# Performance work log

Measured on AMD Instinct MI355X. Metric: run time of the kernel, lower is better.

Reference implementation:

```python
"""Hybrid interleaved diffusion / flow-matching backbone over latent tokens with a context prefix.

Inputs:  x (BATCH, SEQ, D_MODEL) noisy latent tokens on a grid of width GRID_W,
         c (BATCH, D_MODEL) conditioning vector, ctx (BATCH, CTX_LEN, D_MODEL) context tokens,
         c_ctx (D_MODEL,) learned modulation vector for context tokens, plus per-layer weights.
Output:  (BATCH, SEQ, D_MODEL) latent stream after DEPTH layers.
Layer l uses token mixer (l mod 4): 0 windowed GQA with sinks, 1 QK-normed GQA with 2-D axial rotary,
2 multi-head latent attention, 3 differential attention; each followed by a top-4-of-32 clamped-SwiGLU MoE.
Post-norm DeepNorm residuals x <- LN(alpha*x + gate*sublayer(modulate(x))).
"""
import math
import jax, jax.numpy as jnp
from jax import lax

D_MODEL = 1024
BATCH = 8
SEQ = 2048
DEPTH = 4

GRID_W = 64
CTX_LEN = 256
BLOCK = 128
N_MIXERS = 4
ROPE_BASE = 10000.0
NORM_EPS = 1e-6
LN_EPS = 1e-5
NEG_INF = -1e30
ADA_SCALE = 0.5
WIN_HEADS = 16
WIN_KV_HEADS = 4
WIN_HD = 64
WINDOW = 128
AXG_HEADS = 8
AXG_KV_HEADS = 2
AXG_HD = 128
MLA_HEADS = 16
MLA_Q_LORA = 384
MLA_KV_LORA = 256
MLA_NOPE = 64
MLA_ROPE = 32
MLA_V = 64
DIFF_HEADS = 8
DIFF_HD = 64
N_EXPERTS = 32
TOP_K = 4
EXPERT_FF = 1024
SWIGLU_ALPHA = 1.702
SWIGLU_LIMIT = 7.0
DN_ALPHA = (2 * DEPTH) ** 0.25
DN_BETA = (8 * DEPTH) ** -0.25
N_WIN = (DEPTH + 3) // 4
N_AXG = (DEPTH + 2) // 4
N_MLA = (DEPTH + 1) // 4
N_DIFF = DEPTH // 4


def _layernorm(x, g, b):
    xf = x.astype(jnp.float32)
    mu = jnp.mean(xf, axis=-1, keepdims=True)
    var = jnp.mean(jnp.square(xf - mu), axis=-1, keepdims=True)
    return ((xf - mu) * lax.rsqrt(var + LN_EPS)).astype(x.dtype) * g + b


def _rmsnorm(x, g):
    xf = x.astype(jnp.float32)
    return (xf * lax.rsqrt(jnp.mean(xf * xf, axis=-1, keepdims=True) + NORM_EPS)).astype(x.dtype) * g


def _axial_rope(row, col, dr):
    nf = dr // 4
    inv = ROPE_BASE ** (-jnp.arange(nf, dtype=jnp.float32) / nf)
    ang = jnp.stack([row[:, None] * inv, col[:, None] * inv], axis=1)
    return jnp.cos(ang), jnp.sin(ang)


def _apply_rope(x, tab):
    cos, sin = tab
    nf = x.shape[-1] // 4
    xr = x.reshape(*x.shape[:-1], 2, 2, nf)
    x1, x2 = xr[..., 0, :], xr[..., 1, :]
    shape = (cos.shape[0],) + (1,) * (x.ndim - 3) + cos.shape[1:]
    c = cos.reshape(shape).astype(x.dtype)
    s = sin.reshape(shape).astype(x.dtype)
    return jnp.stack([x1 * c - x2 * s, x1 * s + x2 * c], axis=-2).reshape(x.shape)


def _probs(q, k, scale, mask=None, sink=None):
    s = jnp.einsum('...qhgd,...khd->...hgqk', q, k).astype(jnp.float32) * scale
    if mask is not None:
        s = jnp.where(mask, s, NEG_INF)
    if sink is not None:
        col = jnp.broadcast_to(sink.astype(jnp.float32)[:, :, None, None], s.shape[:-1] + (1,))
        return jax.nn.softmax(jnp.concatenate([s, col], axis=-1), axis=-1)[..., :-1]
    return jax.nn.softmax(s, axis=-1)


def _attend_out(p, v):
    return jnp.einsum('...hgqk,...khd->...qhgd', p.astype(v.dtype), v)


def _sweep(fn, q):
    b_, s_ = q.shape[:2]
    nb = s_ // BLOCK
    qb = jnp.moveaxis(q.reshape(b_, nb, BLOCK, *q.shape[2:]), 1, 0)
    out = lax.map(fn, (jnp.arange(nb), qb))
    return jnp.moveaxis(out, 0, 1).reshape(b_, s_, *out.shape[3:])


def _window_mixer(h, hc, wqkv, bqkv, sink, wo, bo, rope, ctx_out):
    b_, s_, _ = h.shape
    g_ = WIN_HEADS // WIN_KV_HEADS
    nq, nk = WIN_HEADS * WIN_HD, WIN_KV_HEADS * WIN_HD

    def proj(t):
        qkv = t @ wqkv + bqkv
        q = qkv[..., :nq].reshape(*t.shape[:2], WIN_KV_HEADS, g_, WIN_HD)
        k = qkv[..., nq:nq + nk].reshape(*t.shape[:2], WIN_KV_HEADS, WIN_HD)
        v = qkv[..., nq + nk:].reshape(*t.shape[:2], WIN_KV_HEADS, WIN_HD)
        return q, k, v

    q, k, v = proj(h)
    qc, kc, vc = proj(hc)
    q, k = _apply_rope(q, rope), _apply_rope(k, rope)
    scale = WIN_HD ** -0.5
    sink_g = sink.reshape(WIN_KV_HEADS, g_)
    band = BLOCK + 2 * WINDOW
    pad = ((0, 0), (WINDOW, WINDOW), (0, 0), (0, 0))
    kp, vp = jnp.pad(k, pad), jnp.pad(v, pad)
    kj = jnp.arange(band)[None, :]
    in_window = jnp.abs(jnp.arange(BLOCK)[:, None] + WINDOW - kj) <= WINDOW
    ctx_valid = jnp.ones((BLOCK, hc.shape[1]), dtype=bool)

    def block(args):
        idx, qb = args
        start = idx * BLOCK
        kb = lax.dynamic_slice_in_dim(kp, start, band, axis=1)
        vb = lax.dynamic_slice_in_dim(vp, start, band, axis=1)
        kpos = start - WINDOW + kj
        valid = in_window & (kpos >= 0) & (kpos < s_)
        mask = jnp.concatenate([ctx_valid, valid], axis=1)
        p = _probs(qb, jnp.concatenate([kc, kb], axis=1), scale, mask, sink_g)
        return _attend_out(p, jnp.concatenate([vc, vb], axis=1))

    y = _sweep(block, q).reshape(b_, s_, nq) @ wo + bo
    yc = None
    if ctx_out:
        oc = _attend_out(_probs(qc, kc, scale, sink=sink_g), vc)
        yc = oc.reshape(*hc.shape[:2], nq) @ wo + bo
    return y, yc


def _axial_gqa_mixer(h, hc, wqkv, q_norm, k_norm, wo, rope, ctx_out):
    b_, s_, _ = h.shape
    g_ = AXG_HEADS // AXG_KV_HEADS
    nq, nk = AXG_HEADS * AXG_HD, AXG_KV_HEADS * AXG_HD

    def proj(t):
        qkv = t @ wqkv
        q = qkv[..., :nq].reshape(*t.shape[:2], AXG_KV_HEADS, g_, AXG_HD)
        k = qkv[..., nq:nq + nk].reshape(*t.shape[:2], AXG_KV_HEADS, AXG_HD)
        v = qkv[..., nq + nk:].reshape(*t.shape[:2], AXG_KV_HEADS, AXG_HD)
        return _rmsnorm(q, q_norm), _rmsnorm(k, k_norm), v

    q, k, v = proj(h)
    qc, kc, vc = proj(hc)
    q, k = _apply_rope(q, rope), _apply_rope(k, rope)
    scale = AXG_HD ** -0.5
    k_all = jnp.concatenate([kc, k], axis=1)
    v_all = jnp.concatenate([vc, v], axis=1)
    y = _sweep(lambda a: _attend_out(_probs(a[1], k_all, scale), v_all), q).reshape(b_, s_, nq) @ wo
    yc = None
    if ctx_out:
        yc = _attend_out(_probs(qc, kc, scale), vc).reshape(*hc.shape[:2], nq) @ wo
    return y, yc


def _mla_mixer(h, hc, wq_a, q_norm, wq_b, wkv_a, kv_norm, wkv_b, wo, rope, ctx_out):
    b_, s_, _ = h.shape

    def proj(t, rope_tab):
        cq = _rmsnorm(t @ wq_a, q_norm)
        q = (cq @ wq_b).reshape(*t.shape[:2], MLA_HEADS, MLA_NOPE + MLA_ROPE)
        q_nope, q_pe = q[..., :MLA_NOPE], q[..., MLA_NOPE:]
        kv_a = t @ wkv_a
        ckv = _rmsnorm(kv_a[..., :MLA_KV_LORA], kv_norm)
        k_pe = kv_a[..., None, MLA_KV_LORA:]
        kv = (ckv @ wkv_b).reshape(*t.shape[:2], MLA_HEADS, MLA_NOPE + MLA_V)
        k_nope, v = kv[..., :MLA_NOPE], kv[..., MLA_NOPE:]
        if rope_tab is not None:
            q_pe, k_pe = _apply_rope(q_pe, rope_tab), _apply_rope(k_pe, rope_tab)
        q = jnp.concatenate([q_nope, q_pe], axis=-1)[:, :, :, None, :]
        k = jnp.concatenate([k_nope, jnp.broadcast_to(k_pe, k_nope.shape[:-1] + (MLA_ROPE,))], axis=-1)
        return q, k, v

    q, k, v = proj(h, rope)
    qc, kc, vc = proj(hc, None)
    scale = (MLA_NOPE + MLA_ROPE) ** -0.5
    k_all = jnp.concatenate([kc, k], axis=1)
    v_all = jnp.concatenate([vc, v], axis=1)
    nv = MLA_HEADS * MLA_V
    y = _sweep(lambda a: _attend_out(_probs(a[1], k_all, scale), v_all), q).reshape(b_, s_, nv) @ wo
    yc = None
    if ctx_out:
        yc = _attend_out(_probs(qc, kc, scale), vc).reshape(*hc.shape[:2], nv) @ wo
    return y, yc


def _diff_mixer(h, hc, wqkv, lam_p, subln, wo, rope, lambda_init, ctx_out):
    b_, s_, _ = h.shape
    nq = DIFF_HEADS * 2 * DIFF_HD

    def proj(t, rope_tab):
        qkv = t @ wqkv
        q = qkv[..., :nq].reshape(*t.shape[:2], 2 * DIFF_HEADS, DIFF_HD)
        k = qkv[..., nq:2 * nq].reshape(*t.shape[:2], 2 * DIFF_HEADS, DIFF_HD)
        v = qkv[..., 2 * nq:].reshape(*t.shape[:2], DIFF_HEADS, 2 * DIFF_HD)
        if rope_tab is not None:
            q, k = _apply_rope(q, rope_tab), _apply_rope(k, rope_tab)
        return q[..., None, :], k, v

    q, k, v = proj(h, rope)
    qc, kc, vc = proj(hc, None)
    lp = lam_p.astype(jnp.float32)
    lam = jnp.exp(jnp.sum(lp[0] * lp[1])) - jnp.exp(jnp.sum(lp[2] * lp[3])) + lambda_init
    scale = DIFF_HD ** -0.5

    def attend(qb, k_all, v_all):
        p = _probs(qb, k_all, scale)
        p = p.reshape(*p.shape[:-4], DIFF_HEADS, 2, *p.shape[-2:])
        pd = p[..., 0, :, :] - lam * p[..., 1, :, :]
        o = jnp.einsum('...hqk,...khd->...qhd', pd.astype(v_all.dtype), v_all)
        return _rmsnorm(o, subln) * (1.0 - lambda_init)

    k_all = jnp.concatenate([kc, k], axis=1)
    v_all = jnp.concatenate([vc, v], axis=1)
    y = _sweep(lambda a: attend(a[1], k_all, v_all), q).reshape(b_, s_, nq) @ wo
    yc = None
    if ctx_out:
        yc = attend(qc, kc, vc).reshape(*hc.shape[:2], nq) @ wo
    return y, yc


def _clamped_swiglu(u):
    g = jnp.minimum(u[..., ::2], SWIGLU_LIMIT)
    lin = jnp.clip(u[..., 1::2], -SWIGLU_LIMIT, SWIGLU_LIMIT)
    return g * jax.nn.sigmoid(SWIGLU_ALPHA * g) * (lin + 1.0)


def _moe(t, rw, rb, w_in, b_in, w_out, b_out):
    logits = (t @ rw).astype(jnp.float32) + rb.astype(jnp.float32)
    top_v, top_i = lax.top_k(logits, TOP_K)
    gates = jax.nn.softmax(top_v, axis=-1)
    combine = jnp.einsum('tk,tke->te', gates, jax.nn.one_hot(top_i, N_EXPERTS, dtype=jnp.float32)).astype(t.dtype)
    out = jnp.zeros_like(t)
    for e in range(N_EXPERTS):
        u = t @ w_in[e] + b_in[e]
        out = out + combine[:, e:e + 1] * (_clamped_swiglu(u) @ w_out[e] + b_out[e])
    return out


def setup_inputs(seed: int = 0) -> dict:
    key = jax.random.key(seed)
    keys = iter(jax.random.split(key, 64))
    f32 = jnp.float32
    D = D_MODEL

    def nrm(shape, std):
        return jax.random.normal(next(keys), shape, f32) * std

    def gain(shape):
        return 1.0 + nrm(shape, 0.02)

    def vscale(n_qk, n_v):
        return jnp.concatenate([jnp.ones((n_qk,), f32), jnp.full((n_v,), DN_BETA, f32)])

    win_qk = (WIN_HEADS + WIN_KV_HEADS) * WIN_HD
    win_v = WIN_KV_HEADS * WIN_HD
    axg_qk = (AXG_HEADS + AXG_KV_HEADS) * AXG_HD
    axg_v = AXG_KV_HEADS * AXG_HD
    diff_qk = 2 * 2 * DIFF_HEADS * DIFF_HD
    diff_v = DIFF_HEADS * 2 * DIFF_HD
    return {
        'x': nrm((BATCH, SEQ, D), 1.0),
        'c': nrm((BATCH, D), 1.0),
        'ctx': nrm((BATCH, CTX_LEN, D), 1.0),
        'c_ctx': nrm((D,), 1.0),
        'ada_w': nrm((DEPTH, D, 6 * D), ADA_SCALE * D ** -0.5),
        'ada_b': nrm((DEPTH, 6 * D), 0.02),
        'ln1_g': gain((DEPTH, D)),
        'ln1_b': nrm((DEPTH, D), 0.02),
        'ln2_g': gain((DEPTH, D)),
        'ln2_b': nrm((DEPTH, D), 0.02),
        'win_wqkv': nrm((N_WIN, D, win_qk + win_v), D ** -0.5) * vscale(win_qk, win_v),
        'win_bqkv': nrm((N_WIN, win_qk + win_v), 0.02),
        'win_sink': nrm((N_WIN, WIN_HEADS), 0.5),
        'win_wo': nrm((N_WIN, WIN_HEADS * WIN_HD, D), DN_BETA * (WIN_HEADS * WIN_HD) ** -0.5),
        'win_bo': nrm((N_WIN, D), 0.02),
        'axg_wqkv': nrm((N_AXG, D, axg_qk + axg_v), D ** -0.5) * vscale(axg_qk, axg_v),
        'axg_q_norm': gain((N_AXG, AXG_HD)),
        'axg_k_norm': gain((N_AXG, AXG_HD)),
        'axg_wo': nrm((N_AXG, AXG_HEADS * AXG_HD, D), DN_BETA * (AXG_HEADS * AXG_HD) ** -0.5),
        'mla_wq_a': nrm((N_MLA, D, MLA_Q_LORA), D ** -0.5),
        'mla_q_norm': gain((N_MLA, MLA_Q_LORA)),
        'mla_wq_b': nrm((N_MLA, MLA_Q_LORA, MLA_HEADS * (MLA_NOPE + MLA_ROPE)), MLA_Q_LORA ** -0.5),
        'mla_wkv_a': nrm((N_MLA, D, MLA_KV_LORA + MLA_ROPE), D ** -0.5),
        'mla_kv_norm': gain((N_MLA, MLA_KV_LORA)),
        'mla_wkv_b': nrm((N_MLA, MLA_KV_LORA, MLA_HEADS * (MLA_NOPE + MLA_V)), MLA_KV_LORA ** -0.5)
                     * jnp.tile(vscale(MLA_NOPE, MLA_V), MLA_HEADS),
        'mla_wo': nrm((N_MLA, MLA_HEADS * MLA_V, D), DN_BETA * (MLA_HEADS * MLA_V) ** -0.5),
        'diff_wqkv': nrm((N_DIFF, D, diff_qk + diff_v), D ** -0.5) * vscale(diff_qk, diff_v),
        'diff_lambda': nrm((N_DIFF, 4, DIFF_HD), 0.1),
        'diff_subln': gain((N_DIFF, 2 * DIFF_HD)),
        'diff_wo': nrm((N_DIFF, diff_v, D), DN_BETA * diff_v ** -0.5),
        'moe_router_w': nrm((DEPTH, D, N_EXPERTS), D ** -0.5),
        'moe_router_b': nrm((DEPTH, N_EXPERTS), 0.01),
        'moe_w_in': nrm((DEPTH, N_EXPERTS, D, 2 * EXPERT_FF), DN_BETA * D ** -0.5),
        'moe_b_in': nrm((DEPTH, N_EXPERTS, 2 * EXPERT_FF), 0.02),
        'moe_w_out': nrm((DEPTH, N_EXPERTS, EXPERT_FF, D), DN_BETA * EXPERT_FF ** -0.5),
        'moe_b_out': nrm((DEPTH, N_EXPERTS, D), 0.02),
    }


def reference(x, c, ctx, c_ctx, ada_w, ada_b, ln1_g, ln1_b, ln2_g, ln2_b,
              win_wqkv, win_bqkv, win_sink, win_wo, win_bo,
              axg_wqkv, axg_q_norm, axg_k_norm, axg_wo,
              mla_wq_a, mla_q_norm, mla_wq_b, mla_wkv_a, mla_kv_norm, mla_wkv_b, mla_wo,
              diff_wqkv, diff_lambda, diff_subln, diff_wo,
              moe_router_w, moe_router_b, moe_w_in, moe_b_in, moe_w_out, moe_b_out):
    b_, s_, d_ = x.shape
    rows = s_ // GRID_W
    r_idx, c_idx = jnp.meshgrid(jnp.arange(rows), jnp.arange(GRID_W), indexing='ij')
    row = r_idx.reshape(-1).astype(jnp.float32)
    col = c_idx.reshape(-1).astype(jnp.float32)
    rope_64 = _axial_rope(row, col, WIN_HD)
    rope_128 = _axial_rope(row, col, AXG_HD)
    rope_mla = _axial_rope(row, col, MLA_ROPE)
    rope_diff = _axial_rope(row, col, DIFF_HD)
    silu_c = jax.nn.silu(c)
    silu_cc = jax.nn.silu(c_ctx)
    moe_args = (moe_router_w, moe_router_b, moe_w_in, moe_b_in, moe_w_out, moe_b_out)

    for l in range(DEPTH):
        last = l == DEPTH - 1
        kind, j = l % N_MIXERS, l // N_MIXERS
        mod = (silu_c @ ada_w[l] + ada_b[l])[:, None, :]
        modc = silu_cc @ ada_w[l] + ada_b[l]
        sh1, sc1, g1, sh2, sc2, g2 = jnp.split(mod, 6, axis=-1)
        csh1, csc1, cg1, csh2, csc2, cg2 = jnp.split(modc, 6, axis=-1)
        h = x * (1.0 + sc1) + sh1
        hc = ctx * (1.0 + csc1) + csh1
        if kind == 0:
            y, yc = _window_mixer(h, hc, win_wqkv[j], win_bqkv[j], win_sink[j], win_wo[j], win_bo[j],
                                  rope_64, not last)
        elif kind == 1:
            y, yc = _axial_gqa_mixer(h, hc, axg_wqkv[j], axg_q_norm[j], axg_k_norm[j], axg_wo[j],
                                     rope_128, not last)
        elif kind == 2:
            y, yc = _mla_mixer(h, hc, mla_wq_a[j], mla_q_norm[j], mla_wq_b[j], mla_wkv_a[j],
                               mla_kv_norm[j], mla_wkv_b[j], mla_wo[j], rope_mla, not last)
        else:
            y, yc = _diff_mixer(h, hc, diff_wqkv[j], diff_lambda[j], diff_subln[j], diff_wo[j],
                                rope_diff, 0.8 - 0.6 * math.exp(-0.3 * l), not last)
        x = _layernorm(DN_ALPHA * x + g1 * y, ln1_g[l], ln1_b[l])
        h = x * (1.0 + sc2) + sh2
        mw = tuple(a[l] for a in moe_args)
        if last:
            y = _moe(h.reshape(-1, d_), *mw).reshape(x.shape)
        else:
            ctx = _layernorm(DN_ALPHA * ctx + cg1 * yc, ln1_g[l], ln1_b[l])
            hc = ctx * (1.0 + csc2) + csh2
            n_ctx = hc.shape[0] * hc.shape[1]
            out = _moe(jnp.concatenate([hc.reshape(-1, d_), h.reshape(-1, d_)], axis=0), *mw)
            ctx = _layernorm(DN_ALPHA * ctx + cg2 * out[:n_ctx].reshape(ctx.shape), ln2_g[l], ln2_b[l])
            y = out[n_ctx:].reshape(x.shape)
        x = _layernorm(DN_ALPHA * x + g2 * y, ln2_g[l], ln2_b[l])
    return x
```

## Files before the change

### kernel.hip

```cpp
#include <hip/hip_runtime.h>
#include <cstdio>
#include <cstdint>

#ifndef MK_PER_PHASE
#define MK_PER_PHASE 0
#endif

#define DI __device__ __forceinline__
#define GAS __attribute__((address_space(1)))
#define LAS __attribute__((address_space(3)))
typedef unsigned short bf16_t;
typedef short bf16x8 __attribute__((ext_vector_type(8)));
typedef float f32x2 __attribute__((ext_vector_type(2)));
typedef float f32x4 __attribute__((ext_vector_type(4)));
typedef float f32x16 __attribute__((ext_vector_type(16)));
typedef unsigned u32x2 __attribute__((ext_vector_type(2)));
typedef unsigned u32x4 __attribute__((ext_vector_type(4)));
typedef __bf16 bfv2 __attribute__((ext_vector_type(2)));

DI unsigned pk2(float lo, float hi) { f32x2 v = {lo, hi}; return __builtin_bit_cast(unsigned, __builtin_convertvector(v, bfv2)); }
DI float bf_lo(unsigned w) { return __uint_as_float(w << 16); }
DI float bf_hi(unsigned w) { return __uint_as_float(w & 0xffff0000u); }
DI float bf2f(bf16_t h) { return __uint_as_float((unsigned)h << 16); }
DI bf16_t f2bf(float f) { return (bf16_t)(pk2(f, 0.f) & 0xffffu); }
DI float shx(float v, int m, int lane) { return __int_as_float(__builtin_amdgcn_ds_bpermute((lane ^ m) << 2, __float_as_int(v))); }
DI float wave_sum(float v, int lane) {
#pragma unroll
    for (int o = 1; o < 64; o <<= 1) v += shx(v, o, lane);
    return v;
}

constexpr int NB = 8, SEQ = 2048, CTXL = 256, DM = 1024, DEPTH = 4;
constexpr int NCTX = NB * CTXL;
constexpr int NT = NCTX + NB * SEQ;
constexpr int NKEY = CTXL + SEQ;
constexpr int NEXP = 32, FF = 1024, CAP = NT;
constexpr int MAXT = 320;
constexpr float DN_ALPHA = 1.681792830507429f;
constexpr float LN_EPS = 1e-5f, NORM_EPS = 1e-6f;
constexpr float LOG2E = 1.4426950408889634f;

constexpr size_t MiB = 1u << 20;
constexpr size_t WS_CTL = 0, CTL_BYTES = 1 * MiB;
constexpr size_t WS_MOD = 1 * MiB;
constexpr size_t WS_ROPE = 2 * MiB;
constexpr size_t WS_WSMALL = 4 * MiB;
constexpr size_t OFF_WQKV0 = 0, OFF_WO0 = 3 * MiB, OFF_WQKV1 = 5 * MiB, OFF_WO1 = 8 * MiB, OFF_WA = 10 * MiB, OFF_WQB = 12 * MiB,
                 OFF_WKVB = 14 * MiB, OFF_WO2 = 15 * MiB, OFF_WQKV3 = 17 * MiB, OFF_WO3 = 23 * MiB;
constexpr size_t WS_WIN = 32 * MiB;
constexpr size_t WS_WOUT = WS_WIN + 512 * MiB;
constexpr size_t WS_X = WS_WOUT + 256 * MiB;
constexpr size_t WS_H = WS_X + 72 * MiB;
constexpr size_t WS_RAW = WS_H + 36 * MiB;
constexpr size_t WS_CQ = WS_RAW + 108 * MiB;
constexpr size_t WS_CKV = WS_CQ + 14 * MiB;
constexpr size_t WS_KPE = WS_CKV + 9 * MiB;
constexpr size_t WS_Q2 = WS_KPE + 2 * MiB;
constexpr size_t WS_KV2 = WS_Q2 + 54 * MiB;
constexpr size_t WS_KF = WS_KV2 + 72 * MiB;
constexpr size_t WS_VT = WS_KF + 54 * MiB;
constexpr size_t WS_O = WS_VT + 36 * MiB;
constexpr size_t WS_Y = WS_O + 36 * MiB;
constexpr size_t WS_LIST = WS_Y + 72 * MiB;
constexpr size_t WS_GATE = WS_LIST + 3 * MiB;
constexpr size_t WS_POS = WS_GATE + 1 * MiB;
constexpr size_t WS_GS = WS_POS + 1 * MiB;
constexpr size_t WS_HS = WS_GS + 1 * MiB;
constexpr size_t WS_ACT = WS_HS + 160 * MiB;
constexpr size_t WS_YS = WS_ACT + 160 * MiB;
constexpr size_t WS_END = WS_YS + 160 * MiB;
constexpr int CW_CNT = 64;
constexpr int CW_BAR = 4096;

constexpr int RT16 = 0, RT32 = RT16 + 2 * 2048 * 2 * 16, RT8 = RT32 + 2 * 2048 * 2 * 32, RT_END = RT8 + 2 * 2048 * 2 * 8;

constexpr int RING_BYTES = 131072;
constexpr int MISC_OFF = RING_BYTES;
constexpr int LDS_BYTES = 147456;
constexpr int MW_TP = 64, MW_CP = 128, MW_TEXP = 192, MW_PTR = 512;

namespace pg8 {
constexpr int BM = 256, BK = 64, HALF = 128, HTB = HALF * BK * 2, STAGE_BYTES = 8 * HTB;
__host__ __device__ __forceinline__ int lds_byte(int r, int c) { const int st = (r >> 4) * 2 + (c >> 5), rr = r & 15, cc = c & 31, ob = rr * 64 + cc * 2; return st * 1024 + (ob ^ (((ob >> 9) & 1) << 5)); }
__host__ __device__ __forceinline__ void stage_rc(int b, int& R, int& C) { const int st = b / 1024, sb = b % 1024, swz = sb ^ (((sb >> 9) & 1) << 5); R = (st >> 1) * 16 + swz / 64; C = (st & 1) * 32 + (swz % 64) / 2; }
__host__ __device__ __forceinline__ int perm32(int rho) { const int n = rho >> 4, i = rho & 15; return 8 * (i >> 2) + 4 * n + (i & 3); }

struct Unit { const char* a; const char* b; int r0, c0, aux; };

template <class Epi, class Sched>
__device__ __forceinline__ void gemm_phase(LAS unsigned char* lds, const int tid, const int K, const Sched& S, const Epi& E) {
    const int wid = __builtin_amdgcn_readfirstlane(tid >> 6), lane = tid & 63, wr = wid >> 2, wc = wid & 3, fr = lane & 15, fq = lane >> 4;
    const int nt = K / BK;
    unsigned voffA[2], voffB[2];
#pragma unroll
    for (int i = 0; i < 2; ++i) { int R, C; stage_rc(tid * 16 + i * 8192, R, C); const int Rb = Epi::PERM ? ((R & ~31) + perm32(R & 31)) : R;
        voffA[i] = (unsigned)(R * K + C) * 2u; voffB[i] = (unsigned)(Rb * K + C) * 2u; }
    const size_t kstep = (size_t)(BK * 2);
    const size_t hstep = (size_t)HALF * K * 2;
    const unsigned ldsw = (unsigned)wid * 1024u;
    const int aoff = lds_byte(wr * 64 + fr, fq * 8), boff = lds_byte(wc * 32 + fr, fq * 8);
#define PG8_SA(b, h) (((b) * 2 + (h)) * HTB)
#define PG8_SB(b, h) ((4 + (b) * 2 + (h)) * HTB)
#define PG8_STAGE(bufoff, gbase, voff) do { _Pragma("unroll") for (int _i = 0; _i < 2; ++_i) \
        __builtin_amdgcn_global_load_lds((const unsigned*)((const char*)(gbase) + (voff)[_i]), (LAS unsigned*)(lds + (bufoff) + ldsw + _i * 8192), 16, 0, 0); } while (0)
#define PG8_LDA(dst, b, h) do { _Pragma("unroll") for (int m = 0; m < 4; ++m) _Pragma("unroll") for (int k = 0; k < 2; ++k) dst[m][k] = *(const LAS bf16x8*)(lds + PG8_SA(b, h) + aoff + m * 2048 + k * 1024); } while (0)
#define PG8_LDB(dst, b, h) do { _Pragma("unroll") for (int n = 0; n < 2; ++n) _Pragma("unroll") for (int k = 0; k < 2; ++k) dst[n][k] = *(const LAS bf16x8*)(lds + PG8_SB(b, h) + boff + n * 2048 + k * 1024); } while (0)
#define PG8_MMA(ai, bj, At, Bt) do { __builtin_amdgcn_s_setprio(1); _Pragma("unroll") for (int m = 0; m < 4; ++m) _Pragma("unroll") for (int n = 0; n < 2; ++n) _Pragma("unroll") for (int k = 0; k < 2; ++k) \
        acc[ai][bj][m][n] = __builtin_amdgcn_mfma_f32_16x16x32_bf16(Bt[n][k], At[m][k], acc[ai][bj][m][n], 0, 0, 0); __builtin_amdgcn_s_setprio(0); } while (0)
#define PG8_WAIT_V(n) asm volatile("s_waitcnt vmcnt(" #n ")" ::: "memory")
#define PG8_WAIT_L(n) asm volatile("s_waitcnt lgkmcnt(" #n ")" ::: "memory")
#define PG8_BAR __builtin_amdgcn_s_barrier()
#define PG8_SCHED __builtin_amdgcn_sched_barrier(0)
    Unit cur, nxt; int ui = 0;
    if (!S.next(0, cur)) return;
    f32x4 acc[2][2][4][2];
#pragma unroll
    for (int a = 0; a < 2; ++a)
#pragma unroll
        for (int b = 0; b < 2; ++b)
#pragma unroll
            for (int m = 0; m < 4; ++m)
#pragma unroll
                for (int n = 0; n < 2; ++n) acc[a][b][m][n] = (f32x4){0.f, 0.f, 0.f, 0.f};
    bf16x8 At[4][2], B0[2][2], B1[2][2];
    const char* cA = cur.a; const char* cB = cur.b;
    PG8_STAGE(PG8_SB(0, 0), cB, voffB); PG8_STAGE(PG8_SB(0, 1), cB + hstep, voffB); PG8_STAGE(PG8_SA(0, 0), cA, voffA); PG8_STAGE(PG8_SA(0, 1), cA + hstep, voffA);
    if (wr == 1) PG8_BAR;
    PG8_WAIT_V(2); PG8_BAR;
    PG8_STAGE(PG8_SB(1, 0), cB + kstep, voffB); PG8_STAGE(PG8_SA(1, 0), cA + kstep, voffA); PG8_STAGE(PG8_SB(1, 1), cB + hstep + kstep, voffB);
    PG8_WAIT_V(6); PG8_BAR;
    for (;;) {
        const bool has_next = S.next(ui + 1, nxt);
        const char* nA = has_next ? nxt.a : cA; const char* nB = has_next ? nxt.b : cB;
        for (int t = 0; t < nt; t += 2) {
            const bool last = (t == nt - 2);
            const char* a1 = cA + (size_t)(t + 1) * kstep;
            const char* a2 = last ? nA : cA + (size_t)(t + 2) * kstep; const char* b2 = last ? nB : cB + (size_t)(t + 2) * kstep;
            const char* a3 = a2 + kstep; const char* b3 = b2 + kstep;
            PG8_LDB(B0, 0, 0); PG8_LDB(B1, 0, 1); PG8_SCHED; PG8_LDA(At, 0, 0); PG8_STAGE(PG8_SA(1, 1), a1 + hstep, voffA);
            PG8_WAIT_V(8); PG8_WAIT_L(0); PG8_BAR; PG8_MMA(0, 0, At, B0); PG8_MMA(0, 1, At, B1); PG8_BAR; PG8_SCHED;
            PG8_LDA(At, 0, 1); PG8_STAGE(PG8_SB(0, 0), b2, voffB); PG8_STAGE(PG8_SB(0, 1), b2 + hstep, voffB); PG8_STAGE(PG8_SA(0, 0), a2, voffA);
            PG8_WAIT_V(8); PG8_WAIT_L(0); PG8_BAR; PG8_MMA(1, 0, At, B0); PG8_MMA(1, 1, At, B1); PG8_BAR; PG8_SCHED;
            PG8_LDB(B0, 1, 0); PG8_LDB(B1, 1, 1); PG8_SCHED; PG8_LDA(At, 1, 0); PG8_STAGE(PG8_SA(0, 1), a2 + hstep, voffA);
            PG8_WAIT_V(8); PG8_WAIT_L(0); PG8_BAR; PG8_MMA(0, 0, At, B0); PG8_MMA(0, 1, At, B1); PG8_BAR; PG8_SCHED;
            PG8_LDA(At, 1, 1); PG8_STAGE(PG8_SB(1, 0), b3, voffB); PG8_STAGE(PG8_SB(1, 1), b3 + hstep, voffB); PG8_STAGE(PG8_SA(1, 0), a3, voffA);
            PG8_WAIT_V(8); PG8_WAIT_L(0); PG8_BAR; PG8_MMA(1, 0, At, B0); PG8_MMA(1, 1, At, B1); PG8_BAR; PG8_SCHED;
        }
        if (wr == 0) PG8_BAR;
        E(acc, cur, wr, wc, fr, fq);
        if (!has_next) break;
#pragma unroll
        for (int a = 0; a < 2; ++a)
#pragma unroll
            for (int b = 0; b < 2; ++b)
#pragma unroll
                for (int m = 0; m < 4; ++m)
#pragma unroll
                    for (int n = 0; n < 2; ++n) acc[a][b][m][n] = (f32x4){0.f, 0.f, 0.f, 0.f};
        cur = nxt; cA = nA; cB = nB; ++ui;
        if (wr == 1) PG8_BAR;
    }
    PG8_WAIT_V(0);
    PG8_BAR;
#undef PG8_SA
#undef PG8_SB
#undef PG8_STAGE
#undef PG8_LDA
#undef PG8_LDB
#undef PG8_MMA
#undef PG8_WAIT_V
#undef PG8_WAIT_L
#undef PG8_BAR
#undef PG8_SCHED
}

struct EpiBf16 {
    static constexpr bool PERM = true;
    bf16_t* O; int ldc; const float* bias;
    DI void operator()(const f32x4 (&acc)[2][2][4][2], const Unit& u, int wr, int wc, int fr, int fq) const {
        const int row0 = u.r0 + wr * 64 + fr, col0 = u.c0 + wc * 32 + 8 * fq;
        f32x4 bv[2][2];
#pragma unroll
        for (int bj = 0; bj < 2; ++bj)
#pragma unroll
            for (int n = 0; n < 2; ++n) bv[bj][n] = bias ? *(const f32x4*)(bias + col0 + bj * HALF + 4 * n) : (f32x4){0.f, 0.f, 0.f, 0.f};
#pragma unroll
        for (int ai = 0; ai < 2; ++ai)
#pragma unroll
            for (int m = 0; m < 4; ++m) { bf16_t* rowp = O + (size_t)(row0 + ai * HALF + m * 16) * ldc + col0;
#pragma unroll
                for (int bj = 0; bj < 2; ++bj) { const f32x4 v0 = acc[ai][bj][m][0] + bv[bj][0], v1 = acc[ai][bj][m][1] + bv[bj][1];
                    u32x4 w; w.x = pk2(v0[0], v0[1]); w.y = pk2(v0[2], v0[3]); w.z = pk2(v1[0], v1[1]); w.w = pk2(v1[2], v1[3]);
                    *(u32x4*)(rowp + bj * HALF) = w; } }
    }
};
struct EpiF32 {
    static constexpr bool PERM = false;
    float* Y; int ldc; const float* bias;
    DI void operator()(const f32x4 (&acc)[2][2][4][2], const Unit& u, int wr, int wc, int fr, int fq) const {
        const int row0 = u.r0 + wr * 64 + fr, col0 = u.c0 + wc * 32 + 4 * fq;
        f32x4 bv[2][2];
#pragma unroll
        for (int bj = 0; bj < 2; ++bj)
#pragma unroll
            for (int n = 0; n < 2; ++n) bv[bj][n] = bias ? *(const f32x4*)(bias + col0 + bj * HALF + 16 * n) : (f32x4){0.f, 0.f, 0.f, 0.f};
#pragma unroll
        for (int ai = 0; ai < 2; ++ai)
#pragma unroll
            for (int m = 0; m < 4; ++m) { float* rowp = Y + (size_t)(row0 + ai * HALF + m * 16) * ldc + col0;
#pragma unroll
                for (int bj = 0; bj < 2; ++bj)
#pragma unroll
                    for (int n = 0; n < 2; ++n) *(f32x4*)(rowp + bj * HALF + 16 * n) = acc[ai][bj][m][n] + bv[bj][n]; }
    }
};
DI float swiglu1(float g, float lin) {
    g = fminf(g, 7.0f); lin = fminf(fmaxf(lin, -7.0f), 7.0f);
    const float s = __builtin_amdgcn_rcpf(1.0f + __builtin_amdgcn_exp2f(-1.702f * LOG2E * g));
    return g * s * (lin + 1.0f);
}
struct EpiSwiglu {
    static constexpr bool PERM = true;
    bf16_t* O; const float* bias;
    DI void operator()(const f32x4 (&acc)[2][2][4][2], const Unit& u, int wr, int wc, int fr, int fq) const {
        const int row0 = u.r0 + wr * 64 + fr, col0 = u.c0 + wc * 32 + 8 * fq;
        const float* bp = bias + (size_t)u.aux * (2 * FF) + col0;
        f32x4 bv[2][2];
#pragma unroll
        for (int bj = 0; bj < 2; ++bj)
#pragma unroll
            for (int n = 0; n < 2; ++n) bv[bj][n] = *(const f32x4*)(bp + bj * HALF + 4 * n);
#pragma unroll
        for (int ai = 0; ai < 2; ++ai)
#pragma unroll
            for (int m = 0; m < 4; ++m) { bf16_t* rowp = O + (size_t)(row0 + ai * HALF + m * 16) * FF + (col0 >> 1);
#pragma unroll
                for (int bj = 0; bj < 2; ++bj) { const f32x4 v0 = acc[ai][bj][m][0] + bv[bj][0], v1 = acc[ai][bj][m][1] + bv[bj][1];
                    u32x2 w; w.x = pk2(swiglu1(v0[0], v0[1]), swiglu1(v0[2], v0[3])); w.y = pk2(swiglu1(v1[0], v1[1]), swiglu1(v1[2], v1[3]));
                    *(u32x2*)(rowp + bj * (HALF / 2)) = w; } }
    }
};
struct EpiMoe2 {
    static constexpr bool PERM = true;
    bf16_t* O; const float* bias; const float* gs;
    DI void operator()(const f32x4 (&acc)[2][2][4][2], const Unit& u, int wr, int wc, int fr, int fq) const {
        const int row0 = u.r0 + wr * 64 + fr, col0 = u.c0 + wc * 32 + 8 * fq;
        const float* bp = bias + (size_t)u.aux * DM + col0;
        f32x4 bv[2][2];
#pragma unroll
        for (int bj = 0; bj < 2; ++bj)
#pragma unroll
            for (int n = 0; n < 2; ++n) bv[bj][n] = *(const f32x4*)(bp + bj * HALF + 4 * n);
#pragma unroll
        for (int ai = 0; ai < 2; ++ai)
#pragma unroll
            for (int m = 0; m < 4; ++m) { const int row = row0 + ai * HALF + m * 16; const float g = gs[row]; bf16_t* rowp = O + (size_t)row * DM + col0;
#pragma unroll
                for (int bj = 0; bj < 2; ++bj) { const f32x4 v0 = (acc[ai][bj][m][0] + bv[bj][0]) * g, v1 = (acc[ai][bj][m][1] + bv[bj][1]) * g;
                    u32x4 w; w.x = pk2(v0[0], v0[1]); w.y = pk2(v0[2], v0[3]); w.z = pk2(v1[0], v1[1]); w.w = pk2(v1[2], v1[3]);
                    *(u32x4*)(rowp + bj * HALF) = w; } }
    }
};
struct DenseOrder {
    const char* A; const char* B; int nN, nunits, G, c, r0; size_t step;
    DI bool next(int i, Unit& u) const {
        const int L = i * G + c; if (L >= nunits) return false;
        const int pm = L / nN, pn = L - pm * nN;
        u.a = A + (size_t)pm * step; u.b = B + (size_t)pn * step; u.r0 = r0 + pm * BM; u.c0 = pn * BM; u.aux = 0; return true;
    }
};
template <int LGN, int BROWS>
struct MoeOrder {
    const char* A; const char* B; const volatile LAS unsigned* misc; int G, c;
    DI bool next(int i, Unit& u) const {
        const int L = i * G + c; const int ntile = __builtin_amdgcn_readfirstlane((int)misc[MW_TP + 32]);
        if (L >= (ntile << LGN)) return false;
        const int T = L >> LGN, pn = L & ((1 << LGN) - 1); const int e = __builtin_amdgcn_readfirstlane((int)misc[MW_TEXP + T]);
        u.a = A + (size_t)T * (256 * 1024 * 2); u.b = B + (size_t)(e * BROWS + pn * 256) * (1024 * 2); u.r0 = T * BM; u.c0 = pn * BM; u.aux = e; return true;
    }
};
}

#define XB_TMO      128
#define XB_XCNT(j)  (256  + 64 * (j))
#define XB_XSUB(j)  (1280 + 64 * (j))
#define XB_XGEN(j)  (2304 + 64 * (j))
#define XB_TOP      3328
#define XB_TOPGEN   3392
#define XCD_BAR_WORDS 3456
#define XB_SPIN_CAP (1u << 18)
DI unsigned xb_ld(unsigned* p)              { return __hip_atomic_load(p, __ATOMIC_RELAXED, __HIP_MEMORY_SCOPE_AGENT); }
DI unsigned xb_add(unsigned* p, unsigned v) { return __hip_atomic_fetch_add(p, v, __ATOMIC_RELAXED, __HIP_MEMORY_SCOPE_AGENT); }
DI unsigned xb_xcc_id() { return (unsigned)__builtin_amdgcn_s_getreg((3 << 11) | 20) & 0xFu; }
#define XB_SPIN(cond, bar) do { unsigned _sp = 0; while (cond) { __builtin_amdgcn_s_sleep(1); \
    if ((++_sp & 255u) == 0u) { if (xb_ld(&(bar)[XB_TMO])) break; if (_sp > XB_SPIN_CAP) { atomicAdd(&(bar)[XB_TMO], 1u); break; } } } } while (0)
struct XcdBarrier { unsigned* bar; unsigned x; volatile LAS unsigned* st; };
DI XcdBarrier xcd_barrier_post(unsigned* bar, volatile LAS unsigned* st) {
    XcdBarrier b; b.bar = bar; b.x = xb_xcc_id(); b.st = st;
    if (threadIdx.x == 0) (void)xb_add(&bar[XB_XCNT(b.x)], 1u);
    return b;
}
DI void xcd_barrier_complete(unsigned* bar, unsigned x, unsigned& nloc, unsigned& nx) {
    const unsigned G = gridDim.x * gridDim.y * gridDim.z;
    unsigned sum, cnt, mine, sp = 0u;
    for (;;) {
        sum = 0u; cnt = 0u; mine = 0u;
#pragma unroll
        for (unsigned j = 0; j < 16; ++j) { const unsigned c = xb_ld(&bar[XB_XCNT(j)]); sum += c; cnt += (c > 0u) ? 1u : 0u; mine = (j == x) ? c : mine; }
        if (sum == G) break;
        __builtin_amdgcn_s_sleep(1);
        if ((++sp & 255u) == 0u) { if (xb_ld(&bar[XB_TMO])) break; if (sp > XB_SPIN_CAP) { atomicAdd(&bar[XB_TMO], 1u); break; } }
    }
    nloc = mine > 0u ? mine : 1u; nx = cnt > 0u ? cnt : 1u;
}
DI void xcd_barrier(const XcdBarrier& b) {
    asm volatile("s_waitcnt vmcnt(0)" ::: "memory");
    __syncthreads();
    if (threadIdx.x == 0) {
        unsigned* bar = b.bar;
        __builtin_amdgcn_s_waitcnt(0);
        unsigned nloc = b.st[0], nx = b.st[1];
        if (nloc == 0u) { xcd_barrier_complete(bar, b.x, nloc, nx); b.st[0] = nloc; b.st[1] = nx; }
        const unsigned old = xb_add(&bar[XB_XSUB(b.x)], 1u);
        const unsigned gen = old / nloc;
        if (old + 1u == (gen + 1u) * nloc) {
            __builtin_amdgcn_fence(__ATOMIC_RELEASE, "agent");
            asm volatile("s_waitcnt vmcnt(0)" ::: "memory");
            const unsigned og = xb_add(&bar[XB_TOP], 1u);
            const unsigned tg = og / nx;
            if (og + 1u == (tg + 1u) * nx) xb_add(&bar[XB_TOPGEN], 1u);
            else XB_SPIN(xb_ld(&bar[XB_TOPGEN]) == tg, bar);
            __builtin_amdgcn_fence(__ATOMIC_ACQUIRE, "agent");
            xb_add(&bar[XB_XGEN(b.x)], 1u);
            asm volatile("s_waitcnt vmcnt(0)" ::: "memory");
        } else {
            XB_SPIN(xb_ld(&bar[XB_XGEN(b.x)]) == gen, bar);
            __builtin_amdgcn_fence(__ATOMIC_ACQUIRE, "agent");
            asm volatile("s_waitcnt vmcnt(0)" ::: "memory");
        }
    }
    __syncthreads();
}

struct Args { const float* in[36]; float* out; unsigned char* ws; int ph_lo, ph_hi; };
enum { I_X = 0, I_C, I_CTX, I_CCTX, I_ADAW, I_ADAB, I_LN1G, I_LN1B, I_LN2G, I_LN2B, I_WIN_WQKV, I_WIN_BQKV, I_WIN_SINK, I_WIN_WO, I_WIN_BO,
       I_AXG_WQKV, I_AXG_QN, I_AXG_KN, I_AXG_WO, I_MLA_WQA, I_MLA_QN, I_MLA_WQB, I_MLA_WKVA, I_MLA_KVN, I_MLA_WKVB, I_MLA_WO,
       I_DIFF_WQKV, I_DIFF_LAM, I_DIFF_SUBLN, I_DIFF_WO, I_RW, I_RB, I_WIN, I_BIN, I_WOUT, I_BOUT };

struct Ctx {
    LAS unsigned char* lds; volatile LAS unsigned* misc; unsigned char* ws; int tid, lane, wave, vcu, G;
};
extern __shared__ __attribute__((aligned(16))) unsigned char lds_raw[];
DI Ctx make_ctx(unsigned char* ws, int wave_s) {
    int bx = blockIdx.x, G = gridDim.x;
    asm volatile("" : "+s"(bx), "+s"(G), "+s"(wave_s));
    unsigned z = 0u; asm volatile("" : "+v"(z));
    const int tid = wave_s * 64 + (int)__builtin_amdgcn_mbcnt_hi(~0u, __builtin_amdgcn_mbcnt_lo(~0u, z));
    Ctx C; C.lds = (LAS unsigned char*)lds_raw; C.misc = (volatile LAS unsigned*)(C.lds + MISC_OFF); C.ws = ws;
    C.tid = tid; C.lane = tid & 63; C.wave = wave_s;
    C.G = G; C.vcu = (G % 8 == 0) ? (bx % 8) * (G / 8) + bx / 8 : bx;
    return C;
}
DI const float* inp(const Ctx& C, int i) {
    const unsigned lo = __builtin_amdgcn_readfirstlane(C.misc[MW_PTR + 2 * i]), hi = __builtin_amdgcn_readfirstlane(C.misc[MW_PTR + 2 * i + 1]);
    return (const float*)(((unsigned long long)hi << 32) | lo);
}
DI int modidx(int row) { return row < NCTX ? 8 : ((row - NCTX) >> 11); }
DI const float* modp(const Ctx& C, int l, int m, int part) { return (const float*)(C.ws + WS_MOD) + ((size_t)(l * 9 + m) * 6 + part) * DM; }

DI void sincos_acc(float ang, float& s, float& c) {
    const double x = (double)ang; const int q = (int)__builtin_rint(x * 0.6366197723675814); const double rd = x - (double)q * 1.5707963267948966;
    const float r = (float)rd, r2 = r * r;
    const float sp = r + r * r2 * (-1.6666654611e-1f + r2 * (8.3321608736e-3f + r2 * (-1.9515295891e-4f)));
    const float cp = 1.0f - 0.5f * r2 + r2 * r2 * (4.166664568298827e-2f + r2 * (-1.388731625493765e-3f + r2 * 2.443315711809948e-5f));
    switch (q & 3) { case 0: s = sp; c = cp; break; case 1: s = cp; c = -sp; break; case 2: s = -sp; c = -cp; break; default: s = -cp; c = sp; break; }
}
DI void cvt_item(const float* src, int N, bf16_t* dst, int Kd, int row_off, int k0, int n0, int lane) {
    const int n = n0 + lane; const bool valid = n < N;
    const float* sp = src + (size_t)k0 * N + (valid ? n : 0);
    float v[64];
#pragma unroll
    for (int i = 0; i < 64; ++i) v[i] = sp[(size_t)i * N];
    if (valid) {
        bf16_t* dp = dst + (size_t)(row_off + n) * Kd + k0;
#pragma unroll
        for (int j = 0; j < 8; ++j) { u32x4 w; w.x = pk2(v[8 * j], v[8 * j + 1]); w.y = pk2(v[8 * j + 2], v[8 * j + 3]); w.z = pk2(v[8 * j + 4], v[8 * j + 5]); w.w = pk2(v[8 * j + 6], v[8 * j + 7]);
            *(u32x4*)(dp + 8 * j) = w; }
    }
}
DI bool cvt_mat(int& r, const float* src, int K, int N, bf16_t* dst, int row_off, int lane) {
    const int nb = (N + 63) >> 6, items = (K >> 6) * nb;
    if (r < items) { const int kb = r / nb, nbk = r - kb * nb; cvt_item(src, N, dst, K, row_off, kb * 64, nbk * 64, lane); return true; }
    r -= items; return false;
}
DI void phase_prologue(int wave_s, unsigned char* ws) {
    const Ctx C = make_ctx(ws, wave_s);
    if (C.vcu < 384) {
        LAS float* sv = (LAS float*)C.lds; LAS float* part = sv + 9 * 1024;
        for (int i = C.tid; i < 9 * 1024; i += 512) { const int m = i >> 10, k = i & 1023; const float c = m < 8 ? inp(C, I_C)[m * 1024 + k] : inp(C, I_CCTX)[k]; sv[i] = c / (1.0f + expf(-c)); }
        __syncthreads();
        for (int it = C.vcu; it < 384; it += C.G) {
            const int l = it / 96, cg = it - l * 96;
            const float* w = inp(C, I_ADAW) + (size_t)l * 1024 * 6144 + cg * 64 + C.lane;
            float acc[9];
#pragma unroll
            for (int m = 0; m < 9; ++m) acc[m] = 0.f;
#pragma unroll 8
            for (int kk = 0; kk < 128; ++kk) { const int k = C.wave * 128 + kk; const float wv = w[(size_t)k * 6144];
#pragma unroll
                for (int m = 0; m < 9; ++m) acc[m] += sv[m * 1024 + k] * wv; }
#pragma unroll
            for (int m = 0; m < 9; ++m) part[(C.wave * 9 + m) * 64 + C.lane] = acc[m];
            __syncthreads();
            for (int i = C.tid; i < 576; i += 512) { const int m = i >> 6, j = i & 63; float s = 0.f;
#pragma unroll
                for (int w8 = 0; w8 < 8; ++w8) s += part[(w8 * 9 + m) * 64 + j];
                const int col = cg * 64 + j; ((float*)(ws + WS_MOD))[(size_t)(l * 9 + m) * 6144 + col] = s + inp(C, I_ADAB)[l * 6144 + col]; }
            __syncthreads();
        }
    }
    {
        float* rt = (float*)(ws + WS_ROPE);
        const int total = 2048 * 2 * (16 + 32 + 8);
        for (int i = C.vcu * 512 + C.tid; i < total; i += C.G * 512) {
            int nf, base, idx = i;
            if (idx < 2048 * 2 * 16) { nf = 16; base = RT16; } else if ((idx -= 2048 * 2 * 16) < 2048 * 2 * 32) { nf = 32; base = RT32; } else { idx -= 2048 * 2 * 32; nf = 8; base = RT8; }
            const int f = idx % nf, half = (idx / nf) & 1, pos = idx / (2 * nf);
            const float pv = (float)(half == 0 ? (pos >> 6) : (pos & 63));
            const float inv = exp2f(-((float)f / (float)nf) * 13.287712379549449f);
            const float ang = pv * inv; float s, c; sincos_acc(ang, s, c);
            rt[base + idx] = c; rt[base + 2048 * 2 * nf + idx] = s;
        }
    }
    {
        bf16_t* wsm = (bf16_t*)(ws + WS_WSMALL);
        const int gw = C.vcu * 8 + C.wave, NGW = C.G * 8;
        constexpr int NI_IN = 128 * 512, NI_OUT = 128 * 256, NI_SMALL = 384 + 256 + 384 + 256 + 96 + 80 + 144 + 128 + 256 + 768 + 256;
        for (int it = gw; it < NI_IN + NI_OUT + NI_SMALL; it += NGW) {
            int r = it;
            if (r < NI_IN) { const int le = r >> 9, q = r & 511; cvt_item(inp(C, I_WIN) + (size_t)le * 1024 * 2048, 2048, (bf16_t*)(ws + WS_WIN) + (size_t)le * 2048 * 1024, 1024, 0, (q >> 5) * 64, (q & 31) * 64, C.lane); continue; }
            r -= NI_IN;
            if (r < NI_OUT) { const int le = r >> 8, q = r & 255; cvt_item(inp(C, I_WOUT) + (size_t)le * 1024 * 1024, 1024, (bf16_t*)(ws + WS_WOUT) + (size_t)le * 1024 * 1024, 1024, 0, (q >> 4) * 64, (q & 15) * 64, C.lane); continue; }
            r -= NI_OUT;
            if (cvt_mat(r, inp(C, I_WIN_WQKV), 1024, 1536, wsm + OFF_WQKV0 / 2, 0, C.lane)) continue;
            if (cvt_mat(r, inp(C, I_WIN_WO), 1024, 1024, wsm + OFF_WO0 / 2, 0, C.lane)) continue;
            if (cvt_mat(r, inp(C, I_AXG_WQKV), 1024, 1536, wsm + OFF_WQKV1 / 2, 0, C.lane)) continue;
            if (cvt_mat(r, inp(C, I_AXG_WO), 1024, 1024, wsm + OFF_WO1 / 2, 0, C.lane)) continue;
            if (cvt_mat(r, inp(C, I_MLA_WQA), 1024, 384, wsm + OFF_WA / 2, 0, C.lane)) continue;
            if (cvt_mat(r, inp(C, I_MLA_WKVA), 1024, 288, wsm + OFF_WA / 2, 384, C.lane)) continue;
            if (cvt_mat(r, inp(C, I_MLA_WQB), 384, 1536, wsm + OFF_WQB / 2, 0, C.lane)) continue;
            if (cvt_mat(r, inp(C, I_MLA_WKVB), 256, 2048, wsm + OFF_WKVB / 2, 0, C.lane)) continue;
            if (cvt_mat(r, inp(C, I_MLA_WO), 1024, 1024, wsm + OFF_WO2 / 2, 0, C.lane)) continue;
            if (cvt_mat(r, inp(C, I_DIFF_WQKV), 1024, 3072, wsm + OFF_WQKV3 / 2, 0, C.lane)) continue;
            cvt_mat(r, inp(C, I_DIFF_WO), 1024, 1024, wsm + OFF_WO3 / 2, 0, C.lane);
        }
        for (int i = C.vcu * 512 + C.tid; i < 96 * 1024 / 8; i += C.G * 512) *(u32x4*)(wsm + OFF_WA / 2 + (size_t)672 * 1024 + (size_t)i * 8) = (u32x4){0u, 0u, 0u, 0u};
    }
}

DI void ld_row(const float* p, int lane, f32x4 (&v)[4]) {
#pragma unroll
    for (int j = 0; j < 4; ++j) v[j] = *(const f32x4*)(p + j * 256 + lane * 4);
}
DI void st_row(float* p, int lane, const f32x4 (&v)[4]) {
#pragma unroll
    for (int j = 0; j < 4; ++j) *(f32x4*)(p + j * 256 + lane * 4) = v[j];
}
DI void st_row_bf(bf16_t* p, int lane, const f32x4 (&v)[4]) {
#pragma unroll
    for (int j = 0; j < 4; ++j) { u32x2 w; w.x = pk2(v[j][0], v[j][1]); w.y = pk2(v[j][2], v[j][3]); *(u32x2*)(p + j * 256 + lane * 4) = w; }
}
DI void layernorm_row(f32x4 (&v)[4], const float* g, const float* b, int lane) {
    float s = 0.f;
#pragma unroll
    for (int j = 0; j < 4; ++j) s += (v[j][0] + v[j][1]) + (v[j][2] + v[j][3]);
    const float mean = wave_sum(s, lane) * (1.0f / DM); float q = 0.f;
#pragma unroll
    for (int j = 0; j < 4; ++j) { v[j] = v[j] - mean; q += (v[j][0] * v[j][0] + v[j][1] * v[j][1]) + (v[j][2] * v[j][2] + v[j][3] * v[j][3]); }
    const float rstd = 1.0f / sqrtf(wave_sum(q, lane) * (1.0f / DM) + LN_EPS);
    f32x4 gg[4], bb[4]; ld_row(g, lane, gg); ld_row(b, lane, bb);
#pragma unroll
    for (int j = 0; j < 4; ++j) v[j] = (v[j] * rstd) * gg[j] + bb[j];
}
DI void modulate_row(const f32x4 (&x)[4], const float* sh, const float* sc, int lane, f32x4 (&h)[4]) {
    f32x4 a[4], b[4]; ld_row(sc, lane, a); ld_row(sh, lane, b);
#pragma unroll
    for (int j = 0; j < 4; ++j) h[j] = x[j] * (1.0f + a[j]) + b[j];
}

DI void phase_modh0(int wave_s, unsigned char* ws_) {
    const Ctx C = make_ctx(ws_, wave_s);
    float* X = (float*)(C.ws + WS_X); bf16_t* H = (bf16_t*)(C.ws + WS_H);
    for (int row = C.vcu * 8 + C.wave; row < NT; row += C.G * 8) {
        const float* src = row < NCTX ? inp(C, I_CTX) + (size_t)row * DM : inp(C, I_X) + (size_t)(row - NCTX) * DM;
        f32x4 v[4], h[4]; ld_row(src, C.lane, v); st_row(X + (size_t)row * DM, C.lane, v);
        const int m = modidx(row); modulate_row(v, modp(C, 0, m, 0), modp(C, 0, m, 1), C.lane, h);
        st_row_bf(H + (size_t)row * DM, C.lane, h);
    }
}

template <int NF> DI void rope_heads(bf16_t* p, int nheads, int stride, const float* rt, int rtbase, int pos, int lane) {
    constexpr int CPH = 2 * (NF / 8);
    const float* ct = rt + rtbase + (size_t)pos * 2 * NF; const float* st = ct + 2048 * 2 * NF;
    for (int c = lane; c < nheads * CPH; c += 64) {
        const int hh = c / CPH, rem = c - hh * CPH, half = rem / (NF / 8), sub = rem - half * (NF / 8);
        bf16_t* x1p = p + hh * stride + half * 2 * NF + sub * 8; bf16_t* x2p = x1p + NF;
        const u32x4 a = *(const u32x4*)x1p, b = *(const u32x4*)x2p;
        const f32x4 c0 = *(const f32x4*)(ct + half * NF + sub * 8), c1 = *(const f32x4*)(ct + half * NF + sub * 8 + 4);
        const f32x4 s0 = *(const f32x4*)(st + half * NF + sub * 8), s1 = *(const f32x4*)(st + half * NF + sub * 8 + 4);
        float x1[8] = {bf_lo(a.x), bf_hi(a.x), bf_lo(a.y), bf_hi(a.y), bf_lo(a.z), bf_hi(a.z), bf_lo(a.w), bf_hi(a.w)};
        float x2[8] = {bf_lo(b.x), bf_hi(b.x), bf_lo(b.y), bf_hi(b.y), bf_lo(b.z), bf_hi(b.z), bf_lo(b.w), bf_hi(b.w)};
        float cc[8] = {c0[0], c0[1], c0[2], c0[3], c1[0], c1[1], c1[2], c1[3]}, ss[8] = {s0[0], s0[1], s0[2], s0[3], s1[0], s1[1], s1[2], s1[3]};
        float y1[8], y2[8];
#pragma unroll
        for (int i = 0; i < 8; ++i) { y1[i] = x1[i] * cc[i] - x2[i] * ss[i]; y2[i] = x1[i] * ss[i] + x2[i] * cc[i]; }
        u32x4 o1, o2; o1.x = pk2(y1[0], y1[1]); o1.y = pk2(y1[2], y1[3]); o1.z = pk2(y1[4], y1[5]); o1.w = pk2(y1[6], y1[7]);
        o2.x = pk2(y2[0], y2[1]); o2.y = pk2(y2[2], y2[3]); o2.z = pk2(y2[4], y2[5]); o2.w = pk2(y2[6], y2[7]);
        *(u32x4*)x1p = o1; *(u32x4*)x2p = o2;
    }
}
DI void vt_items(const Ctx& C, const bf16_t* src, int pitch, int col0, int hstride, int HV, int DV, bf16_t* Vt) {
    const int dvb_n = DV >> 6, items = NB * HV * dvb_n * 36;
    for (int it = C.vcu * 8 + C.wave; it < items; it += C.G * 8) {
        const int kbk = it % 36; int r = it / 36; const int dvb = r % dvb_n; r /= dvb_n; const int hv = r % HV, b = r / HV;
        const int key0 = kbk * 64;
        const int row0 = key0 < CTXL ? b * CTXL + key0 : NCTX + b * SEQ + (key0 - CTXL);
        const bf16_t* sp = src + (size_t)row0 * pitch + col0 + hv * hstride + dvb * 64 + C.lane;
        bf16_t v[64];
#pragma unroll
        for (int i = 0; i < 64; ++i) v[i] = sp[(size_t)i * pitch];
        bf16_t* dp = Vt + ((size_t)(b * HV + hv) * DV + dvb * 64 + C.lane) * NKEY + key0;
#pragma unroll
        for (int j = 0; j < 8; ++j) { u32x4 w; w.x = v[8 * j] | ((unsigned)v[8 * j + 1] << 16); w.y = v[8 * j + 2] | ((unsigned)v[8 * j + 3] << 16);
            w.z = v[8 * j + 4] | ((unsigned)v[8 * j + 5] << 16); w.w = v[8 * j + 6] | ((unsigned)v[8 * j + 7] << 16); *(u32x4*)(dp + 8 * j) = w; }
    }
}
DI int latent_pos(int row) { return (row - NCTX) & (SEQ - 1); }

DI void phase_post(int wave_s, unsigned char* ws, int l) {
    const Ctx C = make_ctx(ws, wave_s); const float* rt = (const float*)(ws + WS_ROPE);
    bf16_t* RAW = (bf16_t*)(ws + WS_RAW); bf16_t* Vt = (bf16_t*)(ws + WS_VT);
    const int gw = C.vcu * 8 + C.wave, NGW = C.G * 8;
    if (l == 0) {
        for (int row = NCTX + gw; row < NT; row += NGW) rope_heads<16>(RAW + (size_t)row * 1536, 20, 64, rt, RT16, latent_pos(row), C.lane);
        vt_items(C, RAW, 1536, 1280, 64, 4, 64, Vt);
    } else if (l == 1) {
        const float* qn = inp(C, I_AXG_QN); const float* kn = inp(C, I_AXG_KN);
        const int half = C.lane >> 5, i = C.lane & 31, d1 = half * 64 + i, d2 = d1 + 32;
        for (int row = gw; row < NT; row += NGW) {
            bf16_t* p = RAW + (size_t)row * 1536; const bool lat = row >= NCTX;
            float cs = 1.f, sn = 0.f;
            if (lat) { const int pos = latent_pos(row); cs = rt[RT32 + (pos * 2 + half) * 32 + i]; sn = rt[RT32 + 2048 * 2 * 32 + (pos * 2 + half) * 32 + i]; }
            for (int hh = 0; hh < 10; ++hh) {
                const float* g = hh < 8 ? qn : kn;
                float x1 = bf2f(p[hh * 128 + d1]), x2 = bf2f(p[hh * 128 + d2]);
                const float ss = wave_sum(x1 * x1 + x2 * x2, C.lane); const float r = 1.0f / sqrtf(ss * (1.0f / 128.0f) + NORM_EPS);
                x1 = x1 * r * g[d1]; x2 = x2 * r * g[d2];
                p[hh * 128 + d1] = f2bf(x1 * cs - x2 * sn); p[hh * 128 + d2] = f2bf(x1 * sn + x2 * cs);
            }
        }
        vt_items(C, RAW, 1536, 1280, 128, 2, 128, Vt);
    } else if (l == 2) {
        bf16_t* CQ = (bf16_t*)(ws + WS_CQ); bf16_t* CKV = (bf16_t*)(ws + WS_CKV); bf16_t* KPE = (bf16_t*)(ws + WS_KPE);
        const float* qn = inp(C, I_MLA_QN); const float* kvn = inp(C, I_MLA_KVN);
        for (int row = gw; row < NT; row += NGW) {
            const bf16_t* p = RAW + (size_t)row * 768;
            float q[6], ssq = 0.f;
#pragma unroll
            for (int j = 0; j < 6; ++j) { q[j] = bf2f(p[j * 64 + C.lane]); ssq += q[j] * q[j]; }
            const float rq = 1.0f / sqrtf(wave_sum(ssq, C.lane) * (1.0f / 384.0f) + NORM_EPS);
#pragma unroll
            for (int j = 0; j < 6; ++j) CQ[(size_t)row * 384 + j * 64 + C.lane] = f2bf(q[j] * rq * qn[j * 64 + C.lane]);
            float kv[4], ssk = 0.f;
#pragma unroll
            for (int j = 0; j < 4; ++j) { kv[j] = bf2f(p[384 + j * 64 + C.lane]); ssk += kv[j] * kv[j]; }
            const float rk = 1.0f / sqrtf(wave_sum(ssk, C.lane) * (1.0f / 256.0f) + NORM_EPS);
#pragma unroll
            for (int j = 0; j < 4; ++j) CKV[(size_t)row * 256 + j * 64 + C.lane] = f2bf(kv[j] * rk * kvn[j * 64 + C.lane]);
            if (C.lane < 16) {
                const int half = C.lane >> 3, f = C.lane & 7; float x1 = bf2f(p[640 + half * 16 + f]), x2 = bf2f(p[640 + half * 16 + 8 + f]);
                float cs = 1.f, sn = 0.f;
                if (row >= NCTX) { const int pos = latent_pos(row); cs = rt[RT8 + (pos * 2 + half) * 8 + f]; sn = rt[RT8 + 2048 * 2 * 8 + (pos * 2 + half) * 8 + f]; }
                KPE[(size_t)row * 32 + half * 16 + f] = f2bf(x1 * cs - x2 * sn); KPE[(size_t)row * 32 + half * 16 + 8 + f] = f2bf(x1 * sn + x2 * cs);
            }
        }
    } else {
        for (int row = NCTX + gw; row < NT; row += NGW) rope_heads<16>(RAW + (size_t)row * 3072, 32, 64, rt, RT16, latent_pos(row), C.lane);
        vt_items(C, RAW, 3072, 2048, 128, 8, 128, Vt);
    }
}
DI void phase_postb(int wave_s, unsigned char* ws) {
    const Ctx C = make_ctx(ws, wave_s); const float* rt = (const float*)(ws + WS_ROPE);
    bf16_t* Q2 = (bf16_t*)(ws + WS_Q2); const bf16_t* KV2 = (const bf16_t*)(ws + WS_KV2); const bf16_t* KPE = (const bf16_t*)(ws + WS_KPE); bf16_t* KF = (bf16_t*)(ws + WS_KF);
    const int gw = C.vcu * 8 + C.wave, NGW = C.G * 8;
    for (int row = gw; row < NT; row += NGW) {
        if (row >= NCTX) rope_heads<8>(Q2 + (size_t)row * 1536 + 64, 16, 96, rt, RT8, latent_pos(row), C.lane);
        for (int c = C.lane; c < 192; c += 64) { const int h = c / 12, j = c - h * 12;
            const u32x4 v = j < 8 ? *(const u32x4*)(KV2 + (size_t)row * 2048 + h * 128 + j * 8) : *(const u32x4*)(KPE + (size_t)row * 32 + (j - 8) * 8);
            *(u32x4*)(KF + (size_t)row * 1536 + h * 96 + j * 8) = v; }
    }
    vt_items(C, KV2, 2048, 64, 128, 16, 64, (bf16_t*)(ws + WS_VT));
}

struct AttnP { const bf16_t* Q; int qp; const bf16_t* K; int kp; const bf16_t* Vt; bf16_t* O; int G; int HV; float cscale; const float* sink; float lam; float osc; const float* subln; };
DI int crow(int reg, int h) { return (reg & 3) + 8 * (reg >> 2) + 4 * h; }

template <int DQK, int DV, bool DIFF, bool WIN>
DI void attn_unit(const Ctx& C, const AttnP& P, int b, int hsel, int qt, bool ctxq) {
    constexpr int KH = DIFF ? 2 : 1, KS = DQK * 2 + 16, VS = 136, KBYTES = KH * 64 * KS, BUFB = KBYTES + DV * VS;
    constexpr int KCH = DQK / 8, NKC = KH * 64 * KCH, NKL = (NKC + 511) / 512, NVC = DV * 8, NVL = NVC / 512;
    constexpr int QROWS = DIFF ? 128 : 256, NKS = DQK / 16, NDV = DV / 32;
    static_assert(2 * BUFB <= RING_BYTES, "attention LDS");
    const int tid = C.tid, lane = C.lane, wave = C.wave, r = lane & 31, h = lane >> 5;
    const int wg = DIFF ? (wave >> 2) : 0, wrow = (DIFF ? (wave & 3) : wave) * 32;
    const int hq = DIFF ? 2 * hsel + wg : hsel, hk0 = DIFF ? 2 * hsel : hsel / P.G, hv = DIFF ? hsel : hsel / P.G;
    const int qrow0 = ctxq ? b * CTXL : NCTX + b * SEQ + qt * QROWS;
    int t_lo = 0, t_hi = 0;
    if (!ctxq) { if (WIN) { t_lo = 4 * qt - 2; if (t_lo < 0) t_lo = 0; t_hi = 4 * qt + 6; if (t_hi > 32) t_hi = 32; } else { t_lo = 0; t_hi = 32; } }
    const int ntile = 4 + (t_hi - t_lo);
    LAS unsigned char* lds = C.lds;
    bf16x8 qf[NKS];
    { const bf16_t* qptr = P.Q + (size_t)(qrow0 + wrow + r) * P.qp + hq * DQK + 8 * h;
#pragma unroll
      for (int ks = 0; ks < NKS; ++ks) qf[ks] = *(const bf16x8*)(qptr + ks * 16); }
    u32x4 kreg[NKL], vreg[NVL];
    const bf16_t* vbase = P.Vt + (size_t)(b * P.HV + hv) * DV * NKEY;
#define ATT_LOAD(j) do { const int _j = (j); const int krow0 = _j < 4 ? b * CTXL + _j * 64 : NCTX + b * SEQ + (t_lo + _j - 4) * 64; const int vkey0 = _j < 4 ? _j * 64 : CTXL + (t_lo + _j - 4) * 64; \
        _Pragma("unroll") for (int i = 0; i < NKL; ++i) { const int c = tid + i * 512; if (NKC % 512 == 0 || c < NKC) { const int kh = c / (64 * KCH), rem = c - kh * (64 * KCH), key = rem / KCH, dc = rem - key * KCH; \
            kreg[i] = *(const u32x4*)(P.K + (size_t)(krow0 + key) * P.kp + (hk0 + kh) * DQK + dc * 8); } } \
        _Pragma("unroll") for (int i = 0; i < NVL; ++i) { const int c = tid + i * 512; const int dv = c >> 3, kc = c & 7; vreg[i] = *(const u32x4*)(vbase + (size_t)dv * NKEY + vkey0 + kc * 8); } } while (0)
#define ATT_WRITE(buf) do { LAS unsigned char* _b = lds + (buf) * BUFB; \
        _Pragma("unroll") for (int i = 0; i < NKL; ++i) { const int c = tid + i * 512; if (NKC % 512 == 0 || c < NKC) { const int kh = c / (64 * KCH), rem = c - kh * (64 * KCH), key = rem / KCH, dc = rem - key * KCH; \
            *(LAS u32x4*)(_b + kh * 64 * KS + key * KS + dc * 16) = kreg[i]; } } \
        _Pragma("unroll") for (int i = 0; i < NVL; ++i) { const int c = tid + i * 512; const int dv = c >> 3, kc = c & 7; LAS unsigned char* d = _b + KBYTES + dv * VS + kc * 16; \
            *(LAS u32x2*)d = (u32x2){vreg[i].x, vreg[i].y}; *(LAS u32x2*)(d + 8) = (u32x2){vreg[i].z, vreg[i].w}; } } while (0)
    f32x16 o[NDV];
#pragma unroll
    for (int d = 0; d < NDV; ++d)
#pragma unroll
        for (int i = 0; i < 16; ++i) o[d][i] = 0.f;
    float m_run = -INFINITY, l_run = 0.f;
    const int qpos = qt * QROWS + wrow + r;
    __syncthreads();
    ATT_LOAD(0); ATT_WRITE(0);
    __syncthreads();
    for (int j = 0; j < ntile; ++j) {
        const int cur = j & 1;
        const LAS unsigned char* kb_ = lds + cur * BUFB + wg * 64 * KS + r * KS + 16 * h;
        const LAS unsigned char* vb_ = lds + cur * BUFB + KBYTES + r * VS + 8 * h;
        f32x16 s0, s1;
#pragma unroll
        for (int i = 0; i < 16; ++i) { s0[i] = 0.f; s1[i] = 0.f; }
#pragma unroll
        for (int ks = 0; ks < NKS; ++ks) {
            const bf16x8 a0 = *(const LAS bf16x8*)(kb_ + ks * 32), a1 = *(const LAS bf16x8*)(kb_ + 32 * KS + ks * 32);
            s0 = __builtin_amdgcn_mfma_f32_32x32x16_bf16(a0, qf[ks], s0, 0, 0, 0);
            s1 = __builtin_amdgcn_mfma_f32_32x32x16_bf16(a1, qf[ks], s1, 0, 0, 0);
        }
        float mx = -INFINITY;
#pragma unroll
        for (int i = 0; i < 16; ++i) { s0[i] *= P.cscale; s1[i] *= P.cscale; }
        if (WIN) { if (!ctxq && j >= 4) { const int kp0 = (t_lo + j - 4) * 64;
#pragma unroll
            for (int i = 0; i < 16; ++i) { const int k0 = kp0 + crow(i, h), d0 = qpos - k0, d1 = d0 - 32;
                if (d0 > 128 || d0 < -128) s0[i] = -INFINITY; if (d1 > 128 || d1 < -128) s1[i] = -INFINITY; } } }
#pragma unroll
        for (int i = 0; i < 16; ++i) mx = fmaxf(mx, fmaxf(s0[i], s1[i]));
        mx = fmaxf(mx, shx(mx, 32, lane));
        const float m_new = fmaxf(m_run, mx);
        const float alpha = __builtin_amdgcn_exp2f(m_run - m_new);
        float rs = 0.f;
#pragma unroll
        for (int i = 0; i < 16; ++i) { s0[i] = __builtin_amdgcn_exp2f(s0[i] - m_new); s1[i] = __builtin_amdgcn_exp2f(s1[i] - m_new); rs += s0[i] + s1[i]; }
        rs += shx(rs, 32, lane);
        l_run = l_run * alpha + rs; m_run = m_new;
        if (!__all(alpha == 1.0f)) {
#pragma unroll
            for (int d = 0; d < NDV; ++d)
#pragma unroll
                for (int i = 0; i < 16; ++i) o[d][i] *= alpha;
        }
        if (j + 1 < ntile) ATT_LOAD(j + 1);
        bf16x8 pf[2][2];
#pragma unroll
        for (int s = 0; s < 2; ++s) {
            u32x4 w0, w1;
            w0.x = pk2(s0[8 * s + 0], s0[8 * s + 1]); w0.y = pk2(s0[8 * s + 2], s0[8 * s + 3]); w0.z = pk2(s0[8 * s + 4], s0[8 * s + 5]); w0.w = pk2(s0[8 * s + 6], s0[8 * s + 7]);
            w1.x = pk2(s1[8 * s + 0], s1[8 * s + 1]); w1.y = pk2(s1[8 * s + 2], s1[8 * s + 3]); w1.z = pk2(s1[8 * s + 4], s1[8 * s + 5]); w1.w = pk2(s1[8 * s + 6], s1[8 * s + 7]);
            pf[0][s] = __builtin_bit_cast(bf16x8, w0); pf[1][s] = __builtin_bit_cast(bf16x8, w1);
        }
#pragma unroll
        for (int d = 0; d < NDV; ++d)
#pragma unroll
            for (int kb = 0; kb < 2; ++kb)
#pragma unroll
                for (int s = 0; s < 2; ++s) {
                    const LAS unsigned char* vp = vb_ + d * 32 * VS + kb * 64 + s * 32;
                    const u32x2 lo = *(const LAS u32x2*)vp, hi = *(const LAS u32x2*)(vp + 16);
                    const u32x4 vv = {lo.x, lo.y, hi.x, hi.y};
                    o[d] = __builtin_amdgcn_mfma_f32_32x32x16_bf16(__builtin_bit_cast(bf16x8, vv), pf[kb][s], o[d], 0, 0, 0);
                }
        if (j + 1 < ntile) ATT_WRITE(cur ^ 1);
        __syncthreads();
    }
#undef ATT_LOAD
#undef ATT_WRITE
    float lfin = l_run, fsc = 1.0f;
    if (WIN) { const float sk = P.sink[hq] * LOG2E; const float m2 = fmaxf(m_run, sk); fsc = __builtin_amdgcn_exp2f(m_run - m2); lfin = l_run * fsc + __builtin_amdgcn_exp2f(sk - m2); }
    const float inv = fsc / lfin;
    bf16_t* orow = P.O + (size_t)(qrow0 + wrow + r) * DM;
    if (!DIFF) {
#pragma unroll
        for (int d = 0; d < NDV; ++d)
#pragma unroll
            for (int g = 0; g < 4; ++g) { u32x2 w; w.x = pk2(o[d][4 * g] * inv, o[d][4 * g + 1] * inv); w.y = pk2(o[d][4 * g + 2] * inv, o[d][4 * g + 3] * inv);
                *(u32x2*)(orow + hq * DV + d * 32 + 8 * g + 4 * h) = w; }
    } else {
        LAS float* o2 = (LAS float*)lds;
        if (wg == 1) {
#pragma unroll
            for (int d = 0; d < NDV; ++d)
#pragma unroll
                for (int g = 0; g < 4; ++g) *(LAS f32x4*)(o2 + (wrow + r) * 132 + d * 32 + 8 * g + 4 * h) = (f32x4){o[d][4 * g] * inv, o[d][4 * g + 1] * inv, o[d][4 * g + 2] * inv, o[d][4 * g + 3] * inv};
        }
        __syncthreads();
        if (wg == 0) {
            float ssq = 0.f;
#pragma unroll
            for (int d = 0; d < NDV; ++d)
#pragma unroll
                for (int g = 0; g < 4; ++g) { const f32x4 t = *(const LAS f32x4*)(o2 + (wrow + r) * 132 + d * 32 + 8 * g + 4 * h);
#pragma unroll
                    for (int i = 0; i < 4; ++i) { const float v = o[d][4 * g + i] * inv - P.lam * t[i]; o[d][4 * g + i] = v; ssq += v * v; } }
            ssq += shx(ssq, 32, lane);
            const float rn = P.osc / sqrtf(ssq * (1.0f / DV) + NORM_EPS);
#pragma unroll
            for (int d = 0; d < NDV; ++d)
#pragma unroll
                for (int g = 0; g < 4; ++g) { const int dv = d * 32 + 8 * g + 4 * h; const f32x4 sg = *(const f32x4*)(P.subln + dv);
                    u32x2 w; w.x = pk2(o[d][4 * g] * rn * sg[0], o[d][4 * g + 1] * rn * sg[1]); w.y = pk2(o[d][4 * g + 2] * rn * sg[2], o[d][4 * g + 3] * rn * sg[3]);
                    *(u32x2*)(orow + hsel * DV + dv) = w; }
        }
    }
}


DI AttnP attn_base(unsigned char* ws) { AttnP P; P.Vt = (const bf16_t*)(ws + WS_VT); P.O = (bf16_t*)(ws + WS_O); P.sink = nullptr; P.lam = 0.f; P.osc = 1.f; P.subln = nullptr; return P; }
DI void ph_attn0(int wave_s, unsigned char* ws) {
    const Ctx C = make_ctx(ws, wave_s); const float* sink = inp(C, I_WIN_SINK); AttnP P = attn_base(ws); const bf16_t* RAW = (const bf16_t*)(ws + WS_RAW);
    P.Q = RAW; P.qp = 1536; P.K = RAW + 1024; P.kp = 1536; P.G = 4; P.HV = 4; P.cscale = 0.125f * LOG2E; P.sink = sink;
    for (int u = C.vcu; u < 1024 + 128; u += C.G) {
        if (u < 1024) { const int b = u >> 7, rem = u & 127; attn_unit<64, 64, false, true>(C, P, b, rem >> 3, rem & 7, false); }
        else { const int v = u - 1024; attn_unit<64, 64, false, true>(C, P, v >> 4, v & 15, 0, true); }
    }
}
DI void ph_attn1(int wave_s, unsigned char* ws) {
    const Ctx C = make_ctx(ws, wave_s); AttnP P = attn_base(ws); const bf16_t* RAW = (const bf16_t*)(ws + WS_RAW);
    P.Q = RAW; P.qp = 1536; P.K = RAW + 1024; P.kp = 1536; P.G = 4; P.HV = 2; P.cscale = 0.08838834764831845f * LOG2E;
    for (int u = C.vcu; u < 512 + 64; u += C.G) {
        if (u < 512) { const int b = u >> 6, rem = u & 63; attn_unit<128, 128, false, false>(C, P, b, rem >> 3, rem & 7, false); }
        else { const int v = u - 512; attn_unit<128, 128, false, false>(C, P, v >> 3, v & 7, 0, true); }
    }
}
DI void ph_attn2(int wave_s, unsigned char* ws) {
    const Ctx C = make_ctx(ws, wave_s); AttnP P = attn_base(ws);
    P.Q = (const bf16_t*)(ws + WS_Q2); P.qp = 1536; P.K = (const bf16_t*)(ws + WS_KF); P.kp = 1536; P.G = 1; P.HV = 16; P.cscale = 0.10206207261596577f * LOG2E;
    for (int u = C.vcu; u < 1024 + 128; u += C.G) {
        if (u < 1024) { const int b = u >> 7, rem = u & 127; attn_unit<96, 64, false, false>(C, P, b, rem >> 3, rem & 7, false); }
        else { const int v = u - 1024; attn_unit<96, 64, false, false>(C, P, v >> 4, v & 15, 0, true); }
    }
}
DI void ph_attn3(int wave_s, unsigned char* ws) {
    const Ctx C = make_ctx(ws, wave_s); const float* lp = inp(C, I_DIFF_LAM); const float* subln = inp(C, I_DIFF_SUBLN); AttnP P = attn_base(ws); const bf16_t* RAW = (const bf16_t*)(ws + WS_RAW);
    P.Q = RAW; P.qp = 3072; P.K = RAW + 1024; P.kp = 3072; P.G = 1; P.HV = 8; P.cscale = 0.125f * LOG2E; P.subln = subln;
    const float linit = 0.8f - 0.6f * expf(-0.3f * 3.0f);
    const float s1 = wave_sum(lp[C.lane] * lp[64 + C.lane], C.lane), s2 = wave_sum(lp[128 + C.lane] * lp[192 + C.lane], C.lane);
    P.lam = expf(s1) - expf(s2) + linit; P.osc = 1.0f - linit;
    for (int u = C.vcu; u < 1024; u += C.G) { const int b = u >> 7, rem = u & 127; attn_unit<64, 128, true, false>(C, P, b, rem >> 4, rem & 15, false); }
}

DI void moe_tables(const Ctx& C, int l) {
    const unsigned* cnt = (const unsigned*)(C.ws + WS_CTL) + CW_CNT + l * 32;
    __syncthreads();
    if (C.tid == 0) {
        unsigned t = 0, c = 0;
        for (int e = 0; e < NEXP; ++e) { const unsigned n = __hip_atomic_load(cnt + e, __ATOMIC_RELAXED, __HIP_MEMORY_SCOPE_AGENT); C.misc[MW_TP + e] = t; C.misc[MW_CP + e] = c; const unsigned nt = (n + 255u) >> 8;
            for (unsigned i = 0; i < nt; ++i) C.misc[MW_TEXP + t + i] = (unsigned)e; t += nt; c += n; }
        C.misc[MW_TP + 32] = t; C.misc[MW_CP + 32] = c;
    }
    __syncthreads();
}

DI void phase_ln1(int wave_s, unsigned char* ws, int l) {
    const Ctx C = make_ctx(ws, wave_s); float* X = (float*)(ws + WS_X); const float* Y = (const float*)(ws + WS_Y); bf16_t* H = (bf16_t*)(ws + WS_H);
    LAS float* hs = (LAS float*)C.lds;
    LAS float* part = hs + 8 * 1024;
    LAS float* logits = part + 16 * 8 * 32;
    LAS int* lsel = (LAS int*)(logits + 256);
    LAS int* lslot = lsel + 288;
    const int rbase = l == 3 ? NCTX : 0, nchunks = (NT - rbase) / 8; int nmine = 0;
    const float* rw = inp(C, I_RW) + (size_t)l * DM * NEXP; const float* rb = inp(C, I_RB) + l * NEXP;
    float* gate = (float*)(ws + WS_GATE);
    for (int cidx = C.vcu; cidx < nchunks && nmine < 9; cidx += C.G, ++nmine) {
        const int ch = nmine; const int row = rbase + cidx * 8 + C.wave; const int m = modidx(row);
        {
            f32x4 x[4], y[4], g1[4], h[4]; ld_row(X + (size_t)row * DM, C.lane, x); ld_row(Y + (size_t)row * DM, C.lane, y); ld_row(modp(C, l, m, 2), C.lane, g1);
#pragma unroll
            for (int j = 0; j < 4; ++j) x[j] = x[j] * DN_ALPHA + g1[j] * y[j];
            layernorm_row(x, inp(C, I_LN1G) + l * DM, inp(C, I_LN1B) + l * DM, C.lane);
            st_row(X + (size_t)row * DM, C.lane, x);
            modulate_row(x, modp(C, l, m, 3), modp(C, l, m, 4), C.lane, h);
            st_row_bf(H + (size_t)row * DM, C.lane, h);
#pragma unroll
            for (int j = 0; j < 4; ++j) *(LAS f32x4*)(hs + C.wave * 1024 + j * 256 + C.lane * 4) = h[j];
        }
        __syncthreads();
        {
            const int e = C.tid & 31, kq = C.tid >> 5; float acc[8];
#pragma unroll
            for (int r = 0; r < 8; ++r) acc[r] = 0.f;
            for (int dd = 0; dd < 64; dd += 4) { const int d = kq * 64 + dd;
                const float w0 = rw[(d + 0) * 32 + e], w1 = rw[(d + 1) * 32 + e], w2 = rw[(d + 2) * 32 + e], w3 = rw[(d + 3) * 32 + e];
#pragma unroll
                for (int r = 0; r < 8; ++r) { const f32x4 hv = *(const LAS f32x4*)(hs + r * 1024 + d); acc[r] += (hv[0] * w0 + hv[1] * w1) + (hv[2] * w2 + hv[3] * w3); } }
#pragma unroll
            for (int r = 0; r < 8; ++r) part[(kq * 8 + r) * 32 + e] = acc[r];
        }
        __syncthreads();
        if (C.tid < 256) { const int r = C.tid >> 5, e = C.tid & 31; float s = 0.f;
#pragma unroll
            for (int kq = 0; kq < 16; ++kq) s += part[(kq * 8 + r) * 32 + e];
            logits[r * 32 + e] = s + rb[e]; }
        __syncthreads();
        if (C.tid < 8) {
            const int r = C.tid; const int grow = rbase + cidx * 8 + r;
            float v0 = -INFINITY, v1 = -INFINITY, v2 = -INFINITY, v3 = -INFINITY; int i0 = 0, i1 = 0, i2 = 0, i3 = 0;
            for (int e = 0; e < 32; ++e) { const float x = logits[r * 32 + e];
                if (x > v3) { if (x > v2) { v3 = v2; i3 = i2; if (x > v1) { v2 = v1; i2 = i1; if (x > v0) { v1 = v0; i1 = i0; v0 = x; i0 = e; } else { v1 = x; i1 = e; } } else { v2 = x; i2 = e; } } else { v3 = x; i3 = e; } } }
            const float e1 = expf(v1 - v0), e2 = expf(v2 - v0), e3 = expf(v3 - v0), inv = 1.0f / (1.0f + e1 + e2 + e3);
            const int li = (ch * 8 + r) * 4;
            lsel[li] = i0; lsel[li + 1] = i1; lsel[li + 2] = i2; lsel[li + 3] = i3;
            lslot[li] = grow * 4; lslot[li + 1] = grow * 4 + 1; lslot[li + 2] = grow * 4 + 2; lslot[li + 3] = grow * 4 + 3;
            *(f32x4*)(gate + (size_t)grow * 4) = (f32x4){inv, e1 * inv, e2 * inv, e3 * inv};
        }
        __syncthreads();
    }
    if (C.tid < 32) {
        const int e = C.tid, nsel = nmine * 32; int n = 0;
        for (int i = 0; i < nsel; ++i) n += (lsel[i] == e) ? 1 : 0;
        if (n) {
            unsigned* cnt = (unsigned*)(ws + WS_CTL) + CW_CNT + l * 32 + e;
            const unsigned base = __hip_atomic_fetch_add(cnt, (unsigned)n, __ATOMIC_RELAXED, __HIP_MEMORY_SCOPE_AGENT);
            int* list = (int*)(ws + WS_LIST) + (size_t)e * CAP + base; int j = 0;
            for (int i = 0; i < nsel; ++i) if (lsel[i] == e) { list[j] = lslot[i]; ++j; }
        }
    }
    __syncthreads();
}

DI void phase_perm(int wave_s, unsigned char* ws, int l) {
    const Ctx C = make_ctx(ws, wave_s); moe_tables(C, l);
    const int total = (int)C.misc[MW_CP + 32];
    const int* list = (const int*)(ws + WS_LIST); const bf16_t* H = (const bf16_t*)(ws + WS_H); bf16_t* HS = (bf16_t*)(ws + WS_HS);
    int* pos = (int*)(ws + WS_POS); float* gs = (float*)(ws + WS_GS); const float* gate = (const float*)(ws + WS_GATE);
    for (int g = C.vcu * 8 + C.wave; g < total; g += C.G * 8) {
        int e = 0;
        for (int k = 1; k < NEXP; ++k) e += ((int)C.misc[MW_CP + k] <= g) ? 1 : 0;
        const int p = g - (int)C.misc[MW_CP + e]; const int srow = (int)C.misc[MW_TP + e] * 256 + p;
        const int slot = list[(size_t)e * CAP + p]; const int tok = slot >> 2;
        const u32x4* sp = (const u32x4*)(H + (size_t)tok * DM); u32x4* dp = (u32x4*)(HS + (size_t)srow * DM);
        const u32x4 v0 = sp[C.lane], v1 = sp[64 + C.lane]; dp[C.lane] = v0; dp[64 + C.lane] = v1;
        if (C.lane == 0) { pos[slot] = srow; gs[srow] = gate[slot]; }
    }
}

DI void phase_ln2(int wave_s, unsigned char* ws, int l) {
    const Ctx C = make_ctx(ws, wave_s); float* X = (float*)(ws + WS_X); bf16_t* H = (bf16_t*)(ws + WS_H); const bf16_t* YS = (const bf16_t*)(ws + WS_YS); const int* pos = (const int*)(ws + WS_POS);
    const int r0 = l == 3 ? NCTX : 0;
    for (int row = r0 + C.vcu * 8 + C.wave; row < NT; row += C.G * 8) {
        const int m = modidx(row);
        f32x4 x[4], g2[4], ys[4]; ld_row(X + (size_t)row * DM, C.lane, x); ld_row(modp(C, l, m, 5), C.lane, g2);
#pragma unroll
        for (int j = 0; j < 4; ++j) ys[j] = (f32x4){0.f, 0.f, 0.f, 0.f};
        const u32x4 pp = *(const u32x4*)(pos + (size_t)row * 4);
        const unsigned pr[4] = {pp.x, pp.y, pp.z, pp.w};
#pragma unroll
        for (int k = 0; k < 4; ++k) { const bf16_t* yp = YS + (size_t)pr[k] * DM;
#pragma unroll
            for (int j = 0; j < 4; ++j) { const u32x2 w = *(const u32x2*)(yp + j * 256 + C.lane * 4); ys[j] += (f32x4){bf_lo(w.x), bf_hi(w.x), bf_lo(w.y), bf_hi(w.y)}; } }
#pragma unroll
        for (int j = 0; j < 4; ++j) x[j] = x[j] * DN_ALPHA + g2[j] * ys[j];
        layernorm_row(x, inp(C, I_LN2G) + l * DM, inp(C, I_LN2B) + l * DM, C.lane);
        if (l == 3) { st_row((float*)inp(C, 36) + (size_t)(row - NCTX) * DM, C.lane, x); }
        else { st_row(X + (size_t)row * DM, C.lane, x); f32x4 h[4]; modulate_row(x, modp(C, l + 1, m, 0), modp(C, l + 1, m, 1), C.lane, h); st_row_bf(H + (size_t)row * DM, C.lane, h); }
    }
}

DI void ph_gemm_bf16(int wave_s, unsigned char* ws, const bf16_t* A, const bf16_t* Bt, int M, int N, int K, bf16_t* out, int ldc, int bias_idx) {
    const Ctx C = make_ctx(ws, wave_s); const float* bias = bias_idx >= 0 ? inp(C, bias_idx) : nullptr;
    pg8::DenseOrder S; S.A = (const char*)A; S.B = (const char*)Bt; S.nN = N / 256; S.nunits = (M / 256) * S.nN; S.G = C.G; S.c = C.vcu; S.r0 = 0; S.step = (size_t)256 * K * 2;
    pg8::EpiBf16 E{out, ldc, bias};
    pg8::gemm_phase<pg8::EpiBf16, pg8::DenseOrder>(C.lds, C.tid, K, S, E);
}
DI void ph_gemm_wo(int wave_s, unsigned char* ws, const bf16_t* W, int r0, int bias_idx) {
    const Ctx C = make_ctx(ws, wave_s); const float* bias = bias_idx >= 0 ? inp(C, bias_idx) : nullptr;
    pg8::DenseOrder S; S.A = (const char*)((const bf16_t*)(ws + WS_O) + (size_t)r0 * DM); S.B = (const char*)W; S.nN = 4; S.nunits = ((NT - r0) / 256) * 4; S.G = C.G; S.c = C.vcu; S.r0 = r0; S.step = (size_t)256 * 1024 * 2;
    pg8::EpiF32 E{(float*)(ws + WS_Y), DM, bias};
    pg8::gemm_phase<pg8::EpiF32, pg8::DenseOrder>(C.lds, C.tid, 1024, S, E);
}
DI void ph_moe1(int wave_s, unsigned char* ws, int l) {
    const Ctx C = make_ctx(ws, wave_s); const float* b_in = inp(C, I_BIN);
    moe_tables(C, l);
    pg8::MoeOrder<3, 2048> S; S.A = (const char*)(ws + WS_HS); S.B = (const char*)(ws + WS_WIN) + (size_t)l * 32 * 2048 * 1024 * 2; S.misc = C.misc; S.G = C.G; S.c = C.vcu;
    pg8::EpiSwiglu E{(bf16_t*)(ws + WS_ACT), b_in + (size_t)l * 32 * 2048};
    pg8::gemm_phase<pg8::EpiSwiglu, pg8::MoeOrder<3, 2048>>(C.lds, C.tid, 1024, S, E);
}
DI void ph_moe2(int wave_s, unsigned char* ws, int l) {
    const Ctx C = make_ctx(ws, wave_s); const float* b_out = inp(C, I_BOUT);
    moe_tables(C, l);
    pg8::MoeOrder<2, 1024> S; S.A = (const char*)(ws + WS_ACT); S.B = (const char*)(ws + WS_WOUT) + (size_t)l * 32 * 1024 * 1024 * 2; S.misc = C.misc; S.G = C.G; S.c = C.vcu;
    pg8::EpiMoe2 E{(bf16_t*)(ws + WS_YS), b_out + (size_t)l * 32 * 1024, (const float*)(ws + WS_GS)};
    pg8::gemm_phase<pg8::EpiMoe2, pg8::MoeOrder<2, 1024>>(C.lds, C.tid, 1024, S, E);
}

constexpr int NPHASE = 2 + 11 * DEPTH;

__global__ void __launch_bounds__(512, 2) dit_fwd(Args args) {
    {
        LAS unsigned* mz = (LAS unsigned*)((LAS unsigned char*)lds_raw + MISC_OFF);
        for (int u = threadIdx.x; u < (LDS_BYTES - MISC_OFF) / 4; u += 512) mz[u] = 0u;
        __syncthreads();
        if (threadIdx.x == 0) {
#pragma unroll
            for (int i = 0; i < 36; ++i) { const unsigned long long p = (unsigned long long)args.in[i]; mz[MW_PTR + 2 * i] = (unsigned)p; mz[MW_PTR + 2 * i + 1] = (unsigned)(p >> 32); }
            const unsigned long long p = (unsigned long long)args.out; mz[MW_PTR + 72] = (unsigned)p; mz[MW_PTR + 73] = (unsigned)(p >> 32);
        }
        __syncthreads();
    }
    const int wave_s = __builtin_amdgcn_readfirstlane((int)threadIdx.x >> 6);
    const int lo = args.ph_lo, hi = args.ph_hi;
    unsigned char* ws = args.ws;
    XcdBarrier bar; bar.bar = (unsigned*)(ws + WS_CTL) + CW_BAR; bar.x = 0; bar.st = nullptr;
    if (hi - lo > 1) bar = xcd_barrier_post((unsigned*)(ws + WS_CTL) + CW_BAR, (volatile LAS unsigned*)((LAS unsigned char*)lds_raw + MISC_OFF) + 8);
#define IN(k) (lo <= (k) && (k) < hi)
#define SEAM(k) do { if ((k) + 1 < hi) xcd_barrier(bar); } while (0)
    bf16_t* wsm = (bf16_t*)(ws + WS_WSMALL);
    if (IN(0)) { phase_prologue(wave_s, ws); SEAM(0); }
    if (IN(1)) { phase_modh0(wave_s, ws); SEAM(1); }
    for (int l = 0; l < DEPTH; ++l) {
        const int pb = 2 + 11 * l;
        if (IN(pb + 0)) {
            const bf16_t* W = wsm + (l == 0 ? OFF_WQKV0 : l == 1 ? OFF_WQKV1 : l == 2 ? OFF_WA : OFF_WQKV3) / 2;
            const int N = l == 2 ? 768 : (l == 3 ? 3072 : 1536);
            ph_gemm_bf16(wave_s, ws, (const bf16_t*)(ws + WS_H), W, NT, N, 1024, (bf16_t*)(ws + WS_RAW), N, l == 0 ? (int)I_WIN_BQKV : -1);
            SEAM(pb + 0);
        }
        if (IN(pb + 1)) { phase_post(wave_s, ws, l); SEAM(pb + 1); }
        if (l == 2) {
            if (IN(pb + 2)) {
                for (int j = 0; j < 2; ++j)
                    ph_gemm_bf16(wave_s, ws, (const bf16_t*)(ws + (j == 0 ? WS_CQ : WS_CKV)), wsm + (j == 0 ? OFF_WQB : OFF_WKVB) / 2, NT, j == 0 ? 1536 : 2048, j == 0 ? 384 : 256,
                                 (bf16_t*)(ws + (j == 0 ? WS_Q2 : WS_KV2)), j == 0 ? 1536 : 2048, -1);
                SEAM(pb + 2);
            }
            if (IN(pb + 3)) { phase_postb(wave_s, ws); SEAM(pb + 3); }
        }
        if (IN(pb + 4)) {
            if (l == 0) ph_attn0(wave_s, ws); else if (l == 1) ph_attn1(wave_s, ws); else if (l == 2) ph_attn2(wave_s, ws); else ph_attn3(wave_s, ws);
            SEAM(pb + 4);
        }
        if (IN(pb + 5)) {
            const bf16_t* W = wsm + (l == 0 ? OFF_WO0 : l == 1 ? OFF_WO1 : l == 2 ? OFF_WO2 : OFF_WO3) / 2;
            ph_gemm_wo(wave_s, ws, W, l == 3 ? NCTX : 0, l == 0 ? (int)I_WIN_BO : -1);
            SEAM(pb + 5);
        }
        if (IN(pb + 6)) { phase_ln1(wave_s, ws, l); SEAM(pb + 6); }
        if (IN(pb + 7)) { phase_perm(wave_s, ws, l); SEAM(pb + 7); }
        if (IN(pb + 8)) { ph_moe1(wave_s, ws, l); SEAM(pb + 8); }
        if (IN(pb + 9)) { ph_moe2(wave_s, ws, l); SEAM(pb + 9); }
        if (IN(pb + 10)) { phase_ln2(wave_s, ws, l); SEAM(pb + 10); }
    }
#undef IN
#undef SEAM
}

extern "C" void kernel_launch(void* const* d_in, const int* in_sizes, int n_in, void* d_out, int out_size, void* d_ws, size_t ws_size, hipStream_t stream) {
    static int grid = 0;
    if (grid == 0) {
        if (n_in != 36 || out_size != NB * SEQ * DM || ws_size < WS_END) { fprintf(stderr, "kernel_launch: unexpected shapes (n_in %d out %d ws %zu need %zu)\n", n_in, out_size, ws_size, (size_t)WS_END); grid = -1; return; }
        int dev = 0, cus = 0, per_cu = 0;
        if (hipGetDevice(&dev) != hipSuccess || hipDeviceGetAttribute(&cus, hipDeviceAttributeMultiprocessorCount, dev) != hipSuccess) { grid = -1; return; }
        if (hipFuncSetAttribute((const void*)dit_fwd, hipFuncAttributeMaxDynamicSharedMemorySize, LDS_BYTES) != hipSuccess) { fprintf(stderr, "kernel_launch: hipFuncSetAttribute failed\n"); grid = -1; return; }
        if (hipOccupancyMaxActiveBlocksPerMultiprocessor(&per_cu, (const void*)dit_fwd, 512, LDS_BYTES) != hipSuccess || per_cu < 1) fprintf(stderr, "kernel_launch: occupancy query says %d\n", per_cu);
        (void)hipGetLastError();
        grid = cus;
    }
    if (grid < 0) return;
    (void)hipMemsetAsync((char*)d_ws + WS_CTL, 0, CTL_BYTES, stream);
    Args a{};
    for (int i = 0; i < 36; ++i) a.in[i] = (const float*)d_in[i];
    a.out = (float*)d_out; a.ws = (unsigned char*)d_ws;
#if MK_PER_PHASE
    for (int ph = 0; ph < NPHASE; ++ph) {
        const int l = ph < 2 ? 0 : (ph - 2) / 11, s = ph < 2 ? 0 : (ph - 2) % 11;
        if (ph >= 2 && (s == 2 || s == 3) && l != 2) continue;
        a.ph_lo = ph; a.ph_hi = ph + 1;
        hipLaunchKernelGGL(dit_fwd, dim3(grid), dim3(512), LDS_BYTES, stream, a);
    }
#else
    a.ph_lo = 0; a.ph_hi = NPHASE;
    hipLaunchKernelGGL(dit_fwd, dim3(grid), dim3(512), LDS_BYTES, stream, a);
#endif
    const hipError_t le = hipPeekAtLastError();
    if (le != hipSuccess) fprintf(stderr, "kernel_launch: launch failed: %s\n", hipGetErrorName(le));
}
```

Baseline: 5.644 ms.

## Gather MoE rows in-GEMM via buffer loads and scatter outputs, drop permute phase

Removes the separate permutation phase that copied routed tokens into a contiguous per-expert buffer. The first MoE GEMM now gathers A rows directly from the hidden-state buffer through per-row offsets taken from the routing list, prefetching the next tile's indices into LDS. The second MoE GEMM scatters gated outputs straight to token slots. GEMM staging moves to buffer-resource loads with 32-bit offsets, plus a few side tweaks: a hi/lo bf16 router-weight table, a vectorized QK-norm/rope post pass, a two-row LN2 loop and a larger unroll. Gathered loads and scattered stores are less contiguous, and a PROBE_DOUBLE timing macro is added (off by default).

```diff
diff --git a/kernel.hip b/kernel.hip
--- a/kernel.hip
+++ b/kernel.hip
@@ -6,6 +6,10 @@
 #define MK_PER_PHASE 0
 #endif
 
+#ifndef PROBE_DOUBLE
+#define PROBE_DOUBLE 0
+#endif
+#define PREP(bit) for (int rep_ = 0; rep_ < 1 + ((PROBE_DOUBLE >> (bit)) & 1); ++rep_)
 #define DI __device__ __forceinline__
 #define GAS __attribute__((address_space(1)))
 #define LAS __attribute__((address_space(3)))
@@ -68,7 +72,9 @@
 constexpr size_t WS_HS = WS_GS + 1 * MiB;
 constexpr size_t WS_ACT = WS_HS + 160 * MiB;
 constexpr size_t WS_YS = WS_ACT + 160 * MiB;
-constexpr size_t WS_END = WS_YS + 160 * MiB;
+constexpr size_t WS_HLO = WS_YS + 160 * MiB;
+constexpr size_t WS_RWT = WS_HLO + 36 * MiB;
+constexpr size_t WS_END = WS_RWT + 1 * MiB;
 constexpr int CW_CNT = 64;
 constexpr int CW_BAR = 4096;
 
@@ -77,7 +83,7 @@
 constexpr int RING_BYTES = 131072;
 constexpr int MISC_OFF = RING_BYTES;
 constexpr int LDS_BYTES = 147456;
-constexpr int MW_TP = 64, MW_CP = 128, MW_TEXP = 192, MW_PTR = 512;
+constexpr int MW_TP = 64, MW_CP = 128, MW_TEXP = 192, MW_PTR = 512, MW_CN = 600, MW_IDX = 1024;
 
 namespace pg8 {
 constexpr int BM = 256, BK = 64, HALF = 128, HTB = HALF * BK * 2, STAGE_BYTES = 8 * HTB;
@@ -85,24 +91,27 @@
 __host__ __device__ __forceinline__ void stage_rc(int b, int& R, int& C) { const int st = b / 1024, sb = b % 1024, swz = sb ^ (((sb >> 9) & 1) << 5); R = (st >> 1) * 16 + swz / 64; C = (st & 1) * 32 + (swz % 64) / 2; }
 __host__ __device__ __forceinline__ int perm32(int rho) { const int n = rho >> 4, i = rho & 15; return 8 * (i >> 2) + 4 * n + (i & 3); }
 
-struct Unit { const char* a; const char* b; int r0, c0, aux; };
-
-template <class Epi, class Sched>
-__device__ __forceinline__ void gemm_phase(LAS unsigned char* lds, const int tid, const int K, const Sched& S, const Epi& E) {
+struct Unit { unsigned ao, bo; int r0, c0, aux; unsigned io; int nvalid; };
+typedef __amdgpu_buffer_rsrc_t rsrc_t;
+DI rsrc_t make_rsrc(const void* base) { return __builtin_amdgcn_make_buffer_rsrc((void*)base, 0, 0x7fffffff, 0x00020000); }
+
+template <bool GATHER, class Epi, class Sched>
+__device__ __forceinline__ void gemm_phase(LAS unsigned char* lds, LAS int* idxbuf, const int* list, const int tid, const int K, const rsrc_t rsA, const rsrc_t rsB, const Sched& S, const Epi& E) {
     const int wid = __builtin_amdgcn_readfirstlane(tid >> 6), lane = tid & 63, wr = wid >> 2, wc = wid & 3, fr = lane & 15, fq = lane >> 4;
     const int nt = K / BK;
-    unsigned voffA[2], voffB[2];
+    unsigned voffA[2], voffB[2], offc[2][2];
 #pragma unroll
     for (int i = 0; i < 2; ++i) { int R, C; stage_rc(tid * 16 + i * 8192, R, C); const int Rb = Epi::PERM ? ((R & ~31) + perm32(R & 31)) : R;
-        voffA[i] = (unsigned)(R * K + C) * 2u; voffB[i] = (unsigned)(Rb * K + C) * 2u; }
-    const size_t kstep = (size_t)(BK * 2);
-    const size_t hstep = (size_t)HALF * K * 2;
+        voffA[i] = (unsigned)(R * K + C) * 2u; voffB[i] = (unsigned)(Rb * K + C) * 2u; offc[0][i] = 0u; offc[1][i] = 0u; }
+    const unsigned hstep = (unsigned)(HALF * K * 2);
     const unsigned ldsw = (unsigned)wid * 1024u;
     const int aoff = lds_byte(wr * 64 + fr, fq * 8), boff = lds_byte(wc * 32 + fr, fq * 8);
 #define PG8_SA(b, h) (((b) * 2 + (h)) * HTB)
 #define PG8_SB(b, h) ((4 + (b) * 2 + (h)) * HTB)
-#define PG8_STAGE(bufoff, gbase, voff) do { _Pragma("unroll") for (int _i = 0; _i < 2; ++_i) \
-        __builtin_amdgcn_global_load_lds((const unsigned*)((const char*)(gbase) + (voff)[_i]), (LAS unsigned*)(lds + (bufoff) + ldsw + _i * 8192), 16, 0, 0); } while (0)
+#define PG8_STAGE(rs, bufoff, soff, voff) do { _Pragma("unroll") for (int _i = 0; _i < 2; ++_i) \
+        __builtin_amdgcn_raw_ptr_buffer_load_lds((rs), (LAS void*)(lds + (bufoff) + ldsw + _i * 8192), 16, (voff)[_i], (soff), 0, 0); } while (0)
+#define PG8_STAGEA(b, h, ub, kt) do { if constexpr (GATHER) PG8_STAGE(rsA, PG8_SA(b, h), (unsigned)(kt) * 128u, offc[h]); else PG8_STAGE(rsA, PG8_SA(b, h), (ub) + (unsigned)(h) * hstep + (unsigned)(kt) * 128u, voffA); } while (0)
+#define PG8_STAGEB(b, h, ub, kt) PG8_STAGE(rsB, PG8_SB(b, h), (ub) + (unsigned)(h) * hstep + (unsigned)(kt) * 128u, voffB)
 #define PG8_LDA(dst, b, h) do { _Pragma("unroll") for (int m = 0; m < 4; ++m) _Pragma("unroll") for (int k = 0; k < 2; ++k) dst[m][k] = *(const LAS bf16x8*)(lds + PG8_SA(b, h) + aoff + m * 2048 + k * 1024); } while (0)
 #define PG8_LDB(dst, b, h) do { _Pragma("unroll") for (int n = 0; n < 2; ++n) _Pragma("unroll") for (int k = 0; k < 2; ++k) dst[n][k] = *(const LAS bf16x8*)(lds + PG8_SB(b, h) + boff + n * 2048 + k * 1024); } while (0)
 #define PG8_MMA(ai, bj, At, Bt) do { __builtin_amdgcn_s_setprio(1); _Pragma("unroll") for (int m = 0; m < 4; ++m) _Pragma("unroll") for (int n = 0; n < 2; ++n) _Pragma("unroll") for (int k = 0; k < 2; ++k) \
@@ -113,6 +122,12 @@
 #define PG8_SCHED __builtin_amdgcn_sched_barrier(0)
     Unit cur, nxt; int ui = 0;
     if (!S.next(0, cur)) return;
+    if constexpr (GATHER) {
+#pragma unroll
+        for (int h = 0; h < 2; ++h)
+#pragma unroll
+            for (int i = 0; i < 2; ++i) { int R, C; stage_rc(tid * 16 + i * 8192, R, C); const int r = h * HALF + R; const int sl = r < cur.nvalid ? list[cur.io + r] : 0; offc[h][i] = (unsigned)(sl >> 2) * (unsigned)(K * 2) + (unsigned)C * 2u; }
+    }
     f32x4 acc[2][2][4][2];
 #pragma unroll
     for (int a = 0; a < 2; ++a)
@@ -123,27 +138,32 @@
 #pragma unroll
                 for (int n = 0; n < 2; ++n) acc[a][b][m][n] = (f32x4){0.f, 0.f, 0.f, 0.f};
     bf16x8 At[4][2], B0[2][2], B1[2][2];
-    const char* cA = cur.a; const char* cB = cur.b;
-    PG8_STAGE(PG8_SB(0, 0), cB, voffB); PG8_STAGE(PG8_SB(0, 1), cB + hstep, voffB); PG8_STAGE(PG8_SA(0, 0), cA, voffA); PG8_STAGE(PG8_SA(0, 1), cA + hstep, voffA);
+    unsigned cA = cur.ao, cB = cur.bo;
+    PG8_STAGEB(0, 0, cB, 0); PG8_STAGEB(0, 1, cB, 0); PG8_STAGEA(0, 0, cA, 0); PG8_STAGEA(0, 1, cA, 0);
     if (wr == 1) PG8_BAR;
     PG8_WAIT_V(2); PG8_BAR;
-    PG8_STAGE(PG8_SB(1, 0), cB + kstep, voffB); PG8_STAGE(PG8_SA(1, 0), cA + kstep, voffA); PG8_STAGE(PG8_SB(1, 1), cB + hstep + kstep, voffB);
+    PG8_STAGEB(1, 0, cB, 1); PG8_STAGEA(1, 0, cA, 1); PG8_STAGEB(1, 1, cB, 1);
     PG8_WAIT_V(6); PG8_BAR;
     for (;;) {
         const bool has_next = S.next(ui + 1, nxt);
-        const char* nA = has_next ? nxt.a : cA; const char* nB = has_next ? nxt.b : cB;
+        const unsigned nA = has_next ? nxt.ao : cA, nB = has_next ? nxt.bo : cB;
+        if constexpr (GATHER) { if (has_next && wid == 0) __builtin_amdgcn_global_load_lds((const unsigned*)(list + nxt.io + lane * 4), (LAS unsigned*)idxbuf, 16, 0, 0); }
         for (int t = 0; t < nt; t += 2) {
             const bool last = (t == nt - 2);
-            const char* a1 = cA + (size_t)(t + 1) * kstep;
-            const char* a2 = last ? nA : cA + (size_t)(t + 2) * kstep; const char* b2 = last ? nB : cB + (size_t)(t + 2) * kstep;
-            const char* a3 = a2 + kstep; const char* b3 = b2 + kstep;
-            PG8_LDB(B0, 0, 0); PG8_LDB(B1, 0, 1); PG8_SCHED; PG8_LDA(At, 0, 0); PG8_STAGE(PG8_SA(1, 1), a1 + hstep, voffA);
+            const unsigned a2 = last ? nA : cA, b2 = last ? nB : cB; const int kt2 = last ? 0 : t + 2;
+            PG8_LDB(B0, 0, 0); PG8_LDB(B1, 0, 1); PG8_SCHED; PG8_LDA(At, 0, 0); PG8_STAGEA(1, 1, cA, t + 1);
             PG8_WAIT_V(8); PG8_WAIT_L(0); PG8_BAR; PG8_MMA(0, 0, At, B0); PG8_MMA(0, 1, At, B1); PG8_BAR; PG8_SCHED;
-            PG8_LDA(At, 0, 1); PG8_STAGE(PG8_SB(0, 0), b2, voffB); PG8_STAGE(PG8_SB(0, 1), b2 + hstep, voffB); PG8_STAGE(PG8_SA(0, 0), a2, voffA);
+            if constexpr (GATHER) { if (last && has_next) {
+#pragma unroll
+                for (int h = 0; h < 2; ++h)
+#pragma unroll
+                    for (int i = 0; i < 2; ++i) { int R, C; stage_rc(tid * 16 + i * 8192, R, C); const int r = h * HALF + R; const int sl = r < nxt.nvalid ? idxbuf[r] : 0; offc[h][i] = (unsigned)(sl >> 2) * (unsigned)(K * 2) + (unsigned)C * 2u; }
+            } }
+            PG8_LDA(At, 0, 1); PG8_STAGEB(0, 0, b2, kt2); PG8_STAGEB(0, 1, b2, kt2); PG8_STAGEA(0, 0, a2, kt2);
             PG8_WAIT_V(8); PG8_WAIT_L(0); PG8_BAR; PG8_MMA(1, 0, At, B0); PG8_MMA(1, 1, At, B1); PG8_BAR; PG8_SCHED;
-            PG8_LDB(B0, 1, 0); PG8_LDB(B1, 1, 1); PG8_SCHED; PG8_LDA(At, 1, 0); PG8_STAGE(PG8_SA(0, 1), a2 + hstep, voffA);
+            PG8_LDB(B0, 1, 0); PG8_LDB(B1, 1, 1); PG8_SCHED; PG8_LDA(At, 1, 0); PG8_STAGEA(0, 1, a2, kt2);
             PG8_WAIT_V(8); PG8_WAIT_L(0); PG8_BAR; PG8_MMA(0, 0, At, B0); PG8_MMA(0, 1, At, B1); PG8_BAR; PG8_SCHED;
-            PG8_LDA(At, 1, 1); PG8_STAGE(PG8_SB(1, 0), b3, voffB); PG8_STAGE(PG8_SB(1, 1), b3 + hstep, voffB); PG8_STAGE(PG8_SA(1, 0), a3, voffA);
+            PG8_LDA(At, 1, 1); PG8_STAGEB(1, 0, b2, kt2 + 1); PG8_STAGEB(1, 1, b2, kt2 + 1); PG8_STAGEA(1, 0, a2, kt2 + 1);
             PG8_WAIT_V(8); PG8_WAIT_L(0); PG8_BAR; PG8_MMA(1, 0, At, B0); PG8_MMA(1, 1, At, B1); PG8_BAR; PG8_SCHED;
         }
         if (wr == 0) PG8_BAR;
@@ -165,6 +185,8 @@
 #undef PG8_SA
 #undef PG8_SB
 #undef PG8_STAGE
+#undef PG8_STAGEA
+#undef PG8_STAGEB
 #undef PG8_LDA
 #undef PG8_LDB
 #undef PG8_MMA
@@ -242,9 +264,9 @@
 };
 struct EpiMoe2 {
     static constexpr bool PERM = true;
-    bf16_t* O; const float* bias; const float* gs;
+    bf16_t* O; const float* bias; const float* gate; const int* list;
     DI void operator()(const f32x4 (&acc)[2][2][4][2], const Unit& u, int wr, int wc, int fr, int fq) const {
-        const int row0 = u.r0 + wr * 64 + fr, col0 = u.c0 + wc * 32 + 8 * fq;
+        const int rl0 = wr * 64 + fr, col0 = u.c0 + wc * 32 + 8 * fq;
         const float* bp = bias + (size_t)u.aux * DM + col0;
         f32x4 bv[2][2];
 #pragma unroll
@@ -254,29 +276,32 @@
 #pragma unroll
         for (int ai = 0; ai < 2; ++ai)
 #pragma unroll
-            for (int m = 0; m < 4; ++m) { const int row = row0 + ai * HALF + m * 16; const float g = gs[row]; bf16_t* rowp = O + (size_t)row * DM + col0;
-#pragma unroll
-                for (int bj = 0; bj < 2; ++bj) { const f32x4 v0 = (acc[ai][bj][m][0] + bv[bj][0]) * g, v1 = (acc[ai][bj][m][1] + bv[bj][1]) * g;
-                    u32x4 w; w.x = pk2(v0[0], v0[1]); w.y = pk2(v0[2], v0[3]); w.z = pk2(v1[0], v1[1]); w.w = pk2(v1[2], v1[3]);
-                    *(u32x4*)(rowp + bj * HALF) = w; } }
+            for (int m = 0; m < 4; ++m) { const int rl = rl0 + ai * HALF + m * 16;
+                if (rl < u.nvalid) { const int slot = list[u.io + rl]; const float g = gate[slot]; bf16_t* rowp = O + (size_t)slot * DM + col0;
+#pragma unroll
+                    for (int bj = 0; bj < 2; ++bj) { const f32x4 v0 = (acc[ai][bj][m][0] + bv[bj][0]) * g, v1 = (acc[ai][bj][m][1] + bv[bj][1]) * g;
+                        u32x4 w; w.x = pk2(v0[0], v0[1]); w.y = pk2(v0[2], v0[3]); w.z = pk2(v1[0], v1[1]); w.w = pk2(v1[2], v1[3]);
+                        *(u32x4*)(rowp + bj * HALF) = w; } } }
     }
 };
 struct DenseOrder {
-    const char* A; const char* B; int nN, nunits, G, c, r0; size_t step;
+    int nN, nunits, G, c, r0; unsigned step;
     DI bool next(int i, Unit& u) const {
         const int L = i * G + c; if (L >= nunits) return false;
         const int pm = L / nN, pn = L - pm * nN;
-        u.a = A + (size_t)pm * step; u.b = B + (size_t)pn * step; u.r0 = r0 + pm * BM; u.c0 = pn * BM; u.aux = 0; return true;
+        u.ao = (unsigned)pm * step; u.bo = (unsigned)pn * step; u.r0 = r0 + pm * BM; u.c0 = pn * BM; u.aux = 0; u.io = 0u; u.nvalid = 256; return true;
     }
 };
 template <int LGN, int BROWS>
 struct MoeOrder {
-    const char* A; const char* B; const volatile LAS unsigned* misc; int G, c;
+    const volatile LAS unsigned* misc; int G, c;
     DI bool next(int i, Unit& u) const {
         const int L = i * G + c; const int ntile = __builtin_amdgcn_readfirstlane((int)misc[MW_TP + 32]);
         if (L >= (ntile << LGN)) return false;
         const int T = L >> LGN, pn = L & ((1 << LGN) - 1); const int e = __builtin_amdgcn_readfirstlane((int)misc[MW_TEXP + T]);
-        u.a = A + (size_t)T * (256 * 1024 * 2); u.b = B + (size_t)(e * BROWS + pn * 256) * (1024 * 2); u.r0 = T * BM; u.c0 = pn * BM; u.aux = e; return true;
+        const int mt = T - __builtin_amdgcn_readfirstlane((int)misc[MW_TP + e]); int nv = __builtin_amdgcn_readfirstlane((int)misc[MW_CN + e]) - mt * 256; if (nv > 256) nv = 256;
+        u.ao = (unsigned)T * (256u * 1024u * 2u); u.bo = (unsigned)(e * BROWS + pn * 256) * (1024u * 2u); u.r0 = T * BM; u.c0 = pn * BM; u.aux = e;
+        u.io = (unsigned)(e * CAP + mt * 256); u.nvalid = nv; return true;
     }
 };
 }
@@ -353,7 +378,7 @@
 extern __shared__ __attribute__((aligned(16))) unsigned char lds_raw[];
 DI Ctx make_ctx(unsigned char* ws, int wave_s) {
     int bx = blockIdx.x, G = gridDim.x;
-    asm volatile("" : "+s"(bx), "+s"(G), "+s"(wave_s));
+    asm volatile("" : "+s"(bx), "+s"(G), "+s"(wave_s)); asm volatile("" : "+s"(ws));
     unsigned z = 0u; asm volatile("" : "+v"(z));
     const int tid = wave_s * 64 + (int)__builtin_amdgcn_mbcnt_hi(~0u, __builtin_amdgcn_mbcnt_lo(~0u, z));
     Ctx C; C.lds = (LAS unsigned char*)lds_raw; C.misc = (volatile LAS unsigned*)(C.lds + MISC_OFF); C.ws = ws;
@@ -393,8 +418,8 @@
     if (r < items) { const int kb = r / nb, nbk = r - kb * nb; cvt_item(src, N, dst, K, row_off, kb * 64, nbk * 64, lane); return true; }
     r -= items; return false;
 }
-DI void phase_prologue(int wave_s, unsigned char* ws) {
-    const Ctx C = make_ctx(ws, wave_s);
+DI void phase_prologue(int wave_s, unsigned char* ws0) {
+    const Ctx C = make_ctx(ws0, wave_s); unsigned char* ws = C.ws;
     if (C.vcu < 384) {
         LAS float* sv = (LAS float*)C.lds; LAS float* part = sv + 9 * 1024;
         for (int i = C.tid; i < 9 * 1024; i += 512) { const int m = i >> 10, k = i & 1023; const float c = m < 8 ? inp(C, I_C)[m * 1024 + k] : inp(C, I_CCTX)[k]; sv[i] = c / (1.0f + expf(-c)); }
@@ -405,7 +430,7 @@
             float acc[9];
 #pragma unroll
             for (int m = 0; m < 9; ++m) acc[m] = 0.f;
-#pragma unroll 8
+#pragma unroll 32
             for (int kk = 0; kk < 128; ++kk) { const int k = C.wave * 128 + kk; const float wv = w[(size_t)k * 6144];
 #pragma unroll
                 for (int m = 0; m < 9; ++m) acc[m] += sv[m * 1024 + k] * wv; }
@@ -454,6 +479,9 @@
             if (cvt_mat(r, inp(C, I_DIFF_WQKV), 1024, 3072, wsm + OFF_WQKV3 / 2, 0, C.lane)) continue;
             cvt_mat(r, inp(C, I_DIFF_WO), 1024, 1024, wsm + OFF_WO3 / 2, 0, C.lane);
         }
+        for (int i = C.vcu * 512 + C.tid; i < 4 * 32 * 1024; i += C.G * 512) { const int k = i & 1023, e = (i >> 10) & 31, l = i >> 15;
+            const float w = inp(C, I_RW)[((size_t)l * 1024 + k) * 32 + e]; const bf16_t hi = f2bf(w); bf16_t* rwt = (bf16_t*)(ws + WS_RWT) + (size_t)l * 2 * 32 * 1024;
+            rwt[e * 1024 + k] = hi; rwt[32 * 1024 + e * 1024 + k] = f2bf(w - bf2f(hi)); }
         for (int i = C.vcu * 512 + C.tid; i < 96 * 1024 / 8; i += C.G * 512) *(u32x4*)(wsm + OFF_WA / 2 + (size_t)672 * 1024 + (size_t)i * 8) = (u32x4){0u, 0u, 0u, 0u};
     }
 }
@@ -537,8 +565,8 @@
 }
 DI int latent_pos(int row) { return (row - NCTX) & (SEQ - 1); }
 
-DI void phase_post(int wave_s, unsigned char* ws, int l) {
-    const Ctx C = make_ctx(ws, wave_s); const float* rt = (const float*)(ws + WS_ROPE);
+DI void phase_post(int wave_s, unsigned char* ws0, int l) {
+    const Ctx C = make_ctx(ws0, wave_s); unsigned char* ws = C.ws; const float* rt = (const float*)(ws + WS_ROPE);
     bf16_t* RAW = (bf16_t*)(ws + WS_RAW); bf16_t* Vt = (bf16_t*)(ws + WS_VT);
     const int gw = C.vcu * 8 + C.wave, NGW = C.G * 8;
     if (l == 0) {
@@ -546,17 +574,26 @@
         vt_items(C, RAW, 1536, 1280, 64, 4, 64, Vt);
     } else if (l == 1) {
         const float* qn = inp(C, I_AXG_QN); const float* kn = inp(C, I_AXG_KN);
-        const int half = C.lane >> 5, i = C.lane & 31, d1 = half * 64 + i, d2 = d1 + 32;
+        const int hs = C.lane >> 5, half = (C.lane >> 4) & 1, q2 = (C.lane & 15) * 2, d1 = half * 64 + q2, d2 = d1 + 32;
+        const f32x2 gq1 = *(const f32x2*)(qn + d1), gq2 = *(const f32x2*)(qn + d2), gk1 = *(const f32x2*)(kn + d1), gk2 = *(const f32x2*)(kn + d2);
         for (int row = gw; row < NT; row += NGW) {
             bf16_t* p = RAW + (size_t)row * 1536; const bool lat = row >= NCTX;
-            float cs = 1.f, sn = 0.f;
-            if (lat) { const int pos = latent_pos(row); cs = rt[RT32 + (pos * 2 + half) * 32 + i]; sn = rt[RT32 + 2048 * 2 * 32 + (pos * 2 + half) * 32 + i]; }
-            for (int hh = 0; hh < 10; ++hh) {
-                const float* g = hh < 8 ? qn : kn;
-                float x1 = bf2f(p[hh * 128 + d1]), x2 = bf2f(p[hh * 128 + d2]);
-                const float ss = wave_sum(x1 * x1 + x2 * x2, C.lane); const float r = 1.0f / sqrtf(ss * (1.0f / 128.0f) + NORM_EPS);
-                x1 = x1 * r * g[d1]; x2 = x2 * r * g[d2];
-                p[hh * 128 + d1] = f2bf(x1 * cs - x2 * sn); p[hh * 128 + d2] = f2bf(x1 * sn + x2 * cs);
+            f32x2 cs = {1.f, 1.f}, sn = {0.f, 0.f};
+            if (lat) { const int pos = latent_pos(row); cs = *(const f32x2*)(rt + RT32 + (pos * 2 + half) * 32 + q2); sn = *(const f32x2*)(rt + RT32 + 2048 * 2 * 32 + (pos * 2 + half) * 32 + q2); }
+            unsigned w1[5], w2[5];
+#pragma unroll
+            for (int ps = 0; ps < 5; ++ps) { const int hh = ps * 2 + hs; w1[ps] = *(const unsigned*)(p + hh * 128 + d1); w2[ps] = *(const unsigned*)(p + hh * 128 + d2); }
+#pragma unroll
+            for (int ps = 0; ps < 5; ++ps) { const int hh = ps * 2 + hs;
+                float a0 = bf_lo(w1[ps]), a1 = bf_hi(w1[ps]), b0 = bf_lo(w2[ps]), b1 = bf_hi(w2[ps]);
+                float ss = (a0 * a0 + a1 * a1) + (b0 * b0 + b1 * b1);
+#pragma unroll
+                for (int o = 1; o < 32; o <<= 1) ss += shx(ss, o, C.lane);
+                const float r = 1.0f / sqrtf(ss * (1.0f / 128.0f) + NORM_EPS);
+                const bool isq = hh < 8; const f32x2 g1 = isq ? gq1 : gk1, g2 = isq ? gq2 : gk2;
+                a0 = a0 * r * g1[0]; a1 = a1 * r * g1[1]; b0 = b0 * r * g2[0]; b1 = b1 * r * g2[1];
+                *(unsigned*)(p + hh * 128 + d1) = pk2(a0 * cs[0] - b0 * sn[0], a1 * cs[1] - b1 * sn[1]);
+                *(unsigned*)(p + hh * 128 + d2) = pk2(a0 * sn[0] + b0 * cs[0], a1 * sn[1] + b1 * cs[1]);
             }
         }
         vt_items(C, RAW, 1536, 1280, 128, 2, 128, Vt);
@@ -589,8 +626,8 @@
         vt_items(C, RAW, 3072, 2048, 128, 8, 128, Vt);
     }
 }
-DI void phase_postb(int wave_s, unsigned char* ws) {
-    const Ctx C = make_ctx(ws, wave_s); const float* rt = (const float*)(ws + WS_ROPE);
+DI void phase_postb(int wave_s, unsigned char* ws0) {
+    const Ctx C = make_ctx(ws0, wave_s); unsigned char* ws = C.ws; const float* rt = (const float*)(ws + WS_ROPE);
     bf16_t* Q2 = (bf16_t*)(ws + WS_Q2); const bf16_t* KV2 = (const bf16_t*)(ws + WS_KV2); const bf16_t* KPE = (const bf16_t*)(ws + WS_KPE); bf16_t* KF = (bf16_t*)(ws + WS_KF);
     const int gw = C.vcu * 8 + C.wave, NGW = C.G * 8;
     for (int row = gw; row < NT; row += NGW) {
@@ -746,32 +783,32 @@
 
 
 DI AttnP attn_base(unsigned char* ws) { AttnP P; P.Vt = (const bf16_t*)(ws + WS_VT); P.O = (bf16_t*)(ws + WS_O); P.sink = nullptr; P.lam = 0.f; P.osc = 1.f; P.subln = nullptr; return P; }
-DI void ph_attn0(int wave_s, unsigned char* ws) {
-    const Ctx C = make_ctx(ws, wave_s); const float* sink = inp(C, I_WIN_SINK); AttnP P = attn_base(ws); const bf16_t* RAW = (const bf16_t*)(ws + WS_RAW);
+DI void ph_attn0(int wave_s, unsigned char* ws0) {
+    const Ctx C = make_ctx(ws0, wave_s); unsigned char* ws = C.ws; const float* sink = inp(C, I_WIN_SINK); AttnP P = attn_base(ws); const bf16_t* RAW = (const bf16_t*)(ws + WS_RAW);
     P.Q = RAW; P.qp = 1536; P.K = RAW + 1024; P.kp = 1536; P.G = 4; P.HV = 4; P.cscale = 0.125f * LOG2E; P.sink = sink;
     for (int u = C.vcu; u < 1024 + 128; u += C.G) {
         if (u < 1024) { const int b = u >> 7, rem = u & 127; attn_unit<64, 64, false, true>(C, P, b, rem >> 3, rem & 7, false); }
         else { const int v = u - 1024; attn_unit<64, 64, false, true>(C, P, v >> 4, v & 15, 0, true); }
     }
 }
-DI void ph_attn1(int wave_s, unsigned char* ws) {
-    const Ctx C = make_ctx(ws, wave_s); AttnP P = attn_base(ws); const bf16_t* RAW = (const bf16_t*)(ws + WS_RAW);
+DI void ph_attn1(int wave_s, unsigned char* ws0) {
+    const Ctx C = make_ctx(ws0, wave_s); unsigned char* ws = C.ws; AttnP P = attn_base(ws); const bf16_t* RAW = (const bf16_t*)(ws + WS_RAW);
     P.Q = RAW; P.qp = 1536; P.K = RAW + 1024; P.kp = 1536; P.G = 4; P.HV = 2; P.cscale = 0.08838834764831845f * LOG2E;
     for (int u = C.vcu; u < 512 + 64; u += C.G) {
         if (u < 512) { const int b = u >> 6, rem = u & 63; attn_unit<128, 128, false, false>(C, P, b, rem >> 3, rem & 7, false); }
         else { const int v = u - 512; attn_unit<128, 128, false, false>(C, P, v >> 3, v & 7, 0, true); }
     }
 }
-DI void ph_attn2(int wave_s, unsigned char* ws) {
-    const Ctx C = make_ctx(ws, wave_s); AttnP P = attn_base(ws);
+DI void ph_attn2(int wave_s, unsigned char* ws0) {
+    const Ctx C = make_ctx(ws0, wave_s); unsigned char* ws = C.ws; AttnP P = attn_base(ws);
     P.Q = (const bf16_t*)(ws + WS_Q2); P.qp = 1536; P.K = (const bf16_t*)(ws + WS_KF); P.kp = 1536; P.G = 1; P.HV = 16; P.cscale = 0.10206207261596577f * LOG2E;
     for (int u = C.vcu; u < 1024 + 128; u += C.G) {
         if (u < 1024) { const int b = u >> 7, rem = u & 127; attn_unit<96, 64, false, false>(C, P, b, rem >> 3, rem & 7, false); }
         else { const int v = u - 1024; attn_unit<96, 64, false, false>(C, P, v >> 4, v & 15, 0, true); }
     }
 }
-DI void ph_attn3(int wave_s, unsigned char* ws) {
-    const Ctx C = make_ctx(ws, wave_s); const float* lp = inp(C, I_DIFF_LAM); const float* subln = inp(C, I_DIFF_SUBLN); AttnP P = attn_base(ws); const bf16_t* RAW = (const bf16_t*)(ws + WS_RAW);
+DI void ph_attn3(int wave_s, unsigned char* ws0) {
+    const Ctx C = make_ctx(ws0, wave_s); unsigned char* ws = C.ws; const float* lp = inp(C, I_DIFF_LAM); const float* subln = inp(C, I_DIFF_SUBLN); AttnP P = attn_base(ws); const bf16_t* RAW = (const bf16_t*)(ws + WS_RAW);
     P.Q = RAW; P.qp = 3072; P.K = RAW + 1024; P.kp = 3072; P.G = 1; P.HV = 8; P.cscale = 0.125f * LOG2E; P.subln = subln;
     const float linit = 0.8f - 0.6f * expf(-0.3f * 3.0f);
     const float s1 = wave_sum(lp[C.lane] * lp[64 + C.lane], C.lane), s2 = wave_sum(lp[128 + C.lane] * lp[192 + C.lane], C.lane);
@@ -784,69 +821,86 @@
     __syncthreads();
     if (C.tid == 0) {
         unsigned t = 0, c = 0;
-        for (int e = 0; e < NEXP; ++e) { const unsigned n = __hip_atomic_load(cnt + e, __ATOMIC_RELAXED, __HIP_MEMORY_SCOPE_AGENT); C.misc[MW_TP + e] = t; C.misc[MW_CP + e] = c; const unsigned nt = (n + 255u) >> 8;
+#pragma nounroll
+        for (int e = 0; e < NEXP; ++e) { const unsigned n = __hip_atomic_load(cnt + e, __ATOMIC_RELAXED, __HIP_MEMORY_SCOPE_AGENT); C.misc[MW_TP + e] = t; C.misc[MW_CP + e] = c; C.misc[MW_CN + e] = n; const unsigned nt = (n + 255u) >> 8;
             for (unsigned i = 0; i < nt; ++i) C.misc[MW_TEXP + t + i] = (unsigned)e; t += nt; c += n; }
         C.misc[MW_TP + 32] = t; C.misc[MW_CP + 32] = c;
     }
     __syncthreads();
-}
-
-DI void phase_ln1(int wave_s, unsigned char* ws, int l) {
-    const Ctx C = make_ctx(ws, wave_s); float* X = (float*)(ws + WS_X); const float* Y = (const float*)(ws + WS_Y); bf16_t* H = (bf16_t*)(ws + WS_H);
-    LAS float* hs = (LAS float*)C.lds;
-    LAS float* part = hs + 8 * 1024;
-    LAS float* logits = part + 16 * 8 * 32;
-    LAS int* lsel = (LAS int*)(logits + 256);
+    __builtin_amdgcn_sched_barrier(0);
+}
+
+DI void ln1_rows2(const Ctx& C, int l, int row0, int row1, bool two) {
+    unsigned char* ws = C.ws; float* X = (float*)(ws + WS_X); const float* Y = (const float*)(ws + WS_Y); bf16_t* H = (bf16_t*)(ws + WS_H); bf16_t* HLO = (bf16_t*)(ws + WS_HLO);
+    f32x4 xa[4], ya[4], xb[4], yb[4];
+    ld_row(X + (size_t)row0 * DM, C.lane, xa); ld_row(Y + (size_t)row0 * DM, C.lane, ya);
+    if (two) { ld_row(X + (size_t)row1 * DM, C.lane, xb); ld_row(Y + (size_t)row1 * DM, C.lane, yb); }
+#pragma unroll
+    for (int rr = 0; rr < 2; ++rr) {
+        if (rr == 1 && !two) break;
+        const int row = rr ? row1 : row0; const int m = modidx(row);
+        f32x4 x[4], g1[4], h[4]; ld_row(modp(C, l, m, 2), C.lane, g1);
+#pragma unroll
+        for (int j = 0; j < 4; ++j) x[j] = (rr ? xb[j] : xa[j]) * DN_ALPHA + g1[j] * (rr ? yb[j] : ya[j]);
+        layernorm_row(x, inp(C, I_LN1G) + l * DM, inp(C, I_LN1B) + l * DM, C.lane);
+        st_row(X + (size_t)row * DM, C.lane, x);
+        modulate_row(x, modp(C, l, m, 3), modp(C, l, m, 4), C.lane, h);
+#pragma unroll
+        for (int j = 0; j < 4; ++j) {
+            u32x2 whi; whi.x = pk2(h[j][0], h[j][1]); whi.y = pk2(h[j][2], h[j][3]);
+            u32x2 wlo; wlo.x = pk2(h[j][0] - bf_lo(whi.x), h[j][1] - bf_hi(whi.x)); wlo.y = pk2(h[j][2] - bf_lo(whi.y), h[j][3] - bf_hi(whi.y));
+            *(u32x2*)(H + (size_t)row * DM + j * 256 + C.lane * 4) = whi; *(u32x2*)(HLO + (size_t)row * DM + j * 256 + C.lane * 4) = wlo;
+        }
+    }
+}
+DI void phase_ln1(int wave_s, unsigned char* ws0, int l) {
+    const Ctx C = make_ctx(ws0, wave_s); unsigned char* ws = C.ws;
+    LAS float* logits = (LAS float*)C.lds;
+    LAS int* lsel = (LAS int*)(logits + 8 * 16 * 33);
     LAS int* lslot = lsel + 288;
-    const int rbase = l == 3 ? NCTX : 0, nchunks = (NT - rbase) / 8; int nmine = 0;
-    const float* rw = inp(C, I_RW) + (size_t)l * DM * NEXP; const float* rb = inp(C, I_RB) + l * NEXP;
-    float* gate = (float*)(ws + WS_GATE);
-    for (int cidx = C.vcu; cidx < nchunks && nmine < 9; cidx += C.G, ++nmine) {
-        const int ch = nmine; const int row = rbase + cidx * 8 + C.wave; const int m = modidx(row);
-        {
-            f32x4 x[4], y[4], g1[4], h[4]; ld_row(X + (size_t)row * DM, C.lane, x); ld_row(Y + (size_t)row * DM, C.lane, y); ld_row(modp(C, l, m, 2), C.lane, g1);
-#pragma unroll
-            for (int j = 0; j < 4; ++j) x[j] = x[j] * DN_ALPHA + g1[j] * y[j];
-            layernorm_row(x, inp(C, I_LN1G) + l * DM, inp(C, I_LN1B) + l * DM, C.lane);
-            st_row(X + (size_t)row * DM, C.lane, x);
-            modulate_row(x, modp(C, l, m, 3), modp(C, l, m, 4), C.lane, h);
-            st_row_bf(H + (size_t)row * DM, C.lane, h);
-#pragma unroll
-            for (int j = 0; j < 4; ++j) *(LAS f32x4*)(hs + C.wave * 1024 + j * 256 + C.lane * 4) = h[j];
-        }
-        __syncthreads();
-        {
-            const int e = C.tid & 31, kq = C.tid >> 5; float acc[8];
-#pragma unroll
-            for (int r = 0; r < 8; ++r) acc[r] = 0.f;
-            for (int dd = 0; dd < 64; dd += 4) { const int d = kq * 64 + dd;
-                const float w0 = rw[(d + 0) * 32 + e], w1 = rw[(d + 1) * 32 + e], w2 = rw[(d + 2) * 32 + e], w3 = rw[(d + 3) * 32 + e];
-#pragma unroll
-                for (int r = 0; r < 8; ++r) { const f32x4 hv = *(const LAS f32x4*)(hs + r * 1024 + d); acc[r] += (hv[0] * w0 + hv[1] * w1) + (hv[2] * w2 + hv[3] * w3); } }
-#pragma unroll
-            for (int r = 0; r < 8; ++r) part[(kq * 8 + r) * 32 + e] = acc[r];
-        }
-        __syncthreads();
-        if (C.tid < 256) { const int r = C.tid >> 5, e = C.tid & 31; float s = 0.f;
-#pragma unroll
-            for (int kq = 0; kq < 16; ++kq) s += part[(kq * 8 + r) * 32 + e];
-            logits[r * 32 + e] = s + rb[e]; }
-        __syncthreads();
-        if (C.tid < 8) {
-            const int r = C.tid; const int grow = rbase + cidx * 8 + r;
+    const int rbase = l == 3 ? NCTX : 0, nrows = NT - rbase;
+    const int rpb = (nrows + C.G - 1) / C.G;
+    const int brow0 = rbase + C.vcu * rpb; int bn = NT - brow0; if (bn > rpb) bn = rpb; if (bn < 0) bn = 0; if (bn > 72) bn = 72;
+    for (int i = C.wave; i < bn; i += 16) ln1_rows2(C, l, brow0 + i, brow0 + i + 8, i + 8 < bn);
+    asm volatile("s_waitcnt vmcnt(0)" ::: "memory");
+    __syncthreads();
+    const bf16_t* H = (const bf16_t*)(ws + WS_H); const bf16_t* HLO = (const bf16_t*)(ws + WS_HLO);
+    const bf16_t* RWH = (const bf16_t*)(ws + WS_RWT) + (size_t)l * 2 * 32 * 1024; const bf16_t* RWL = RWH + 32 * 1024;
+    const float* rb = inp(C, I_RB) + l * NEXP; float* gate = (float*)(ws + WS_GATE);
+    const int ntile = (bn + 15) >> 4;
+    if (C.wave < ntile) {
+        const int fr = C.lane & 15, fq = C.lane >> 4;
+        int ar = C.wave * 16 + fr; if (ar >= bn) ar = bn - 1;
+        const bf16_t* ah_p = H + (size_t)(brow0 + ar) * DM + fq * 8; const bf16_t* al_p = HLO + (size_t)(brow0 + ar) * DM + fq * 8;
+        const bf16_t* bh_p = RWH + (size_t)fr * DM + fq * 8; const bf16_t* bl_p = RWL + (size_t)fr * DM + fq * 8;
+        f32x4 acc0 = {0.f, 0.f, 0.f, 0.f}, acc1 = {0.f, 0.f, 0.f, 0.f};
+#pragma unroll 4
+        for (int ks = 0; ks < 32; ++ks) {
+            const bf16x8 ah = *(const bf16x8*)(ah_p + ks * 32), al = *(const bf16x8*)(al_p + ks * 32);
+            const bf16x8 bh0 = *(const bf16x8*)(bh_p + ks * 32), bl0 = *(const bf16x8*)(bl_p + ks * 32);
+            const bf16x8 bh1 = *(const bf16x8*)(bh_p + 16 * DM + ks * 32), bl1 = *(const bf16x8*)(bl_p + 16 * DM + ks * 32);
+            acc0 = __builtin_amdgcn_mfma_f32_16x16x32_bf16(ah, bh0, acc0, 0, 0, 0); acc0 = __builtin_amdgcn_mfma_f32_16x16x32_bf16(al, bh0, acc0, 0, 0, 0); acc0 = __builtin_amdgcn_mfma_f32_16x16x32_bf16(ah, bl0, acc0, 0, 0, 0);
+            acc1 = __builtin_amdgcn_mfma_f32_16x16x32_bf16(ah, bh1, acc1, 0, 0, 0); acc1 = __builtin_amdgcn_mfma_f32_16x16x32_bf16(al, bh1, acc1, 0, 0, 0); acc1 = __builtin_amdgcn_mfma_f32_16x16x32_bf16(ah, bl1, acc1, 0, 0, 0);
+        }
+        LAS float* lg = logits + C.wave * 16 * 33;
+        const float rb0 = rb[fr], rb1 = rb[16 + fr];
+#pragma unroll
+        for (int i = 0; i < 4; ++i) { lg[(4 * fq + i) * 33 + fr] = acc0[i] + rb0; lg[(4 * fq + i) * 33 + 16 + fr] = acc1[i] + rb1; }
+        asm volatile("s_waitcnt lgkmcnt(0)" ::: "memory");
+        if (C.lane < 16 && C.wave * 16 + C.lane < bn) {
+            const int r = C.lane, li = (C.wave * 16 + r) * 4, grow = brow0 + C.wave * 16 + r;
             float v0 = -INFINITY, v1 = -INFINITY, v2 = -INFINITY, v3 = -INFINITY; int i0 = 0, i1 = 0, i2 = 0, i3 = 0;
-            for (int e = 0; e < 32; ++e) { const float x = logits[r * 32 + e];
+            for (int e = 0; e < 32; ++e) { const float x = lg[r * 33 + e];
                 if (x > v3) { if (x > v2) { v3 = v2; i3 = i2; if (x > v1) { v2 = v1; i2 = i1; if (x > v0) { v1 = v0; i1 = i0; v0 = x; i0 = e; } else { v1 = x; i1 = e; } } else { v2 = x; i2 = e; } } else { v3 = x; i3 = e; } } }
             const float e1 = expf(v1 - v0), e2 = expf(v2 - v0), e3 = expf(v3 - v0), inv = 1.0f / (1.0f + e1 + e2 + e3);
-            const int li = (ch * 8 + r) * 4;
             lsel[li] = i0; lsel[li + 1] = i1; lsel[li + 2] = i2; lsel[li + 3] = i3;
             lslot[li] = grow * 4; lslot[li + 1] = grow * 4 + 1; lslot[li + 2] = grow * 4 + 2; lslot[li + 3] = grow * 4 + 3;
             *(f32x4*)(gate + (size_t)grow * 4) = (f32x4){inv, e1 * inv, e2 * inv, e3 * inv};
         }
-        __syncthreads();
-    }
+    }
+    __syncthreads();
     if (C.tid < 32) {
-        const int e = C.tid, nsel = nmine * 32; int n = 0;
+        const int e = C.tid, nsel = bn * 4; int n = 0;
         for (int i = 0; i < nsel; ++i) n += (lsel[i] == e) ? 1 : 0;
         if (n) {
             unsigned* cnt = (unsigned*)(ws + WS_CTL) + CW_CNT + l * 32 + e;
@@ -858,69 +912,62 @@
     __syncthreads();
 }
 
-DI void phase_perm(int wave_s, unsigned char* ws, int l) {
-    const Ctx C = make_ctx(ws, wave_s); moe_tables(C, l);
-    const int total = (int)C.misc[MW_CP + 32];
-    const int* list = (const int*)(ws + WS_LIST); const bf16_t* H = (const bf16_t*)(ws + WS_H); bf16_t* HS = (bf16_t*)(ws + WS_HS);
-    int* pos = (int*)(ws + WS_POS); float* gs = (float*)(ws + WS_GS); const float* gate = (const float*)(ws + WS_GATE);
-    for (int g = C.vcu * 8 + C.wave; g < total; g += C.G * 8) {
-        int e = 0;
-        for (int k = 1; k < NEXP; ++k) e += ((int)C.misc[MW_CP + k] <= g) ? 1 : 0;
-        const int p = g - (int)C.misc[MW_CP + e]; const int srow = (int)C.misc[MW_TP + e] * 256 + p;
-        const int slot = list[(size_t)e * CAP + p]; const int tok = slot >> 2;
-        const u32x4* sp = (const u32x4*)(H + (size_t)tok * DM); u32x4* dp = (u32x4*)(HS + (size_t)srow * DM);
-        const u32x4 v0 = sp[C.lane], v1 = sp[64 + C.lane]; dp[C.lane] = v0; dp[64 + C.lane] = v1;
-        if (C.lane == 0) { pos[slot] = srow; gs[srow] = gate[slot]; }
-    }
-}
-
-DI void phase_ln2(int wave_s, unsigned char* ws, int l) {
-    const Ctx C = make_ctx(ws, wave_s); float* X = (float*)(ws + WS_X); bf16_t* H = (bf16_t*)(ws + WS_H); const bf16_t* YS = (const bf16_t*)(ws + WS_YS); const int* pos = (const int*)(ws + WS_POS);
+DI void phase_ln2(int wave_s, unsigned char* ws0, int l) {
+    const Ctx C = make_ctx(ws0, wave_s); unsigned char* ws = C.ws; float* X = (float*)(ws + WS_X); bf16_t* H = (bf16_t*)(ws + WS_H); const bf16_t* YS = (const bf16_t*)(ws + WS_YS);
     const int r0 = l == 3 ? NCTX : 0;
-    for (int row = r0 + C.vcu * 8 + C.wave; row < NT; row += C.G * 8) {
-        const int m = modidx(row);
-        f32x4 x[4], g2[4], ys[4]; ld_row(X + (size_t)row * DM, C.lane, x); ld_row(modp(C, l, m, 5), C.lane, g2);
-#pragma unroll
-        for (int j = 0; j < 4; ++j) ys[j] = (f32x4){0.f, 0.f, 0.f, 0.f};
-        const u32x4 pp = *(const u32x4*)(pos + (size_t)row * 4);
-        const unsigned pr[4] = {pp.x, pp.y, pp.z, pp.w};
-#pragma unroll
-        for (int k = 0; k < 4; ++k) { const bf16_t* yp = YS + (size_t)pr[k] * DM;
-#pragma unroll
-            for (int j = 0; j < 4; ++j) { const u32x2 w = *(const u32x2*)(yp + j * 256 + C.lane * 4); ys[j] += (f32x4){bf_lo(w.x), bf_hi(w.x), bf_lo(w.y), bf_hi(w.y)}; } }
-#pragma unroll
-        for (int j = 0; j < 4; ++j) x[j] = x[j] * DN_ALPHA + g2[j] * ys[j];
-        layernorm_row(x, inp(C, I_LN2G) + l * DM, inp(C, I_LN2B) + l * DM, C.lane);
-        if (l == 3) { st_row((float*)inp(C, 36) + (size_t)(row - NCTX) * DM, C.lane, x); }
-        else { st_row(X + (size_t)row * DM, C.lane, x); f32x4 h[4]; modulate_row(x, modp(C, l + 1, m, 0), modp(C, l + 1, m, 1), C.lane, h); st_row_bf(H + (size_t)row * DM, C.lane, h); }
-    }
-}
-
-DI void ph_gemm_bf16(int wave_s, unsigned char* ws, const bf16_t* A, const bf16_t* Bt, int M, int N, int K, bf16_t* out, int ldc, int bias_idx) {
-    const Ctx C = make_ctx(ws, wave_s); const float* bias = bias_idx >= 0 ? inp(C, bias_idx) : nullptr;
-    pg8::DenseOrder S; S.A = (const char*)A; S.B = (const char*)Bt; S.nN = N / 256; S.nunits = (M / 256) * S.nN; S.G = C.G; S.c = C.vcu; S.r0 = 0; S.step = (size_t)256 * K * 2;
+    for (int rowa = r0 + C.vcu * 8 + C.wave; rowa < NT; rowa += 2 * C.G * 8) {
+        const int rowb = rowa + C.G * 8; const bool two = rowb < NT;
+        f32x4 xs[2][4], ys[2][4];
+#pragma unroll
+        for (int rr = 0; rr < 2; ++rr) { if (rr == 1 && !two) break; const int row = rr ? rowb : rowa;
+            ld_row(X + (size_t)row * DM, C.lane, xs[rr]);
+            u32x2 w[4][4];
+#pragma unroll
+            for (int k = 0; k < 4; ++k)
+#pragma unroll
+                for (int j = 0; j < 4; ++j) w[k][j] = *(const u32x2*)(YS + ((size_t)row * 4 + k) * DM + j * 256 + C.lane * 4);
+#pragma unroll
+            for (int j = 0; j < 4; ++j) { ys[rr][j] = (f32x4){0.f, 0.f, 0.f, 0.f};
+#pragma unroll
+                for (int k = 0; k < 4; ++k) ys[rr][j] += (f32x4){bf_lo(w[k][j].x), bf_hi(w[k][j].x), bf_lo(w[k][j].y), bf_hi(w[k][j].y)}; } }
+#pragma unroll
+        for (int rr = 0; rr < 2; ++rr) { if (rr == 1 && !two) break; const int row = rr ? rowb : rowa; const int m = modidx(row);
+            f32x4 x[4], g2[4]; ld_row(modp(C, l, m, 5), C.lane, g2);
+#pragma unroll
+            for (int j = 0; j < 4; ++j) x[j] = xs[rr][j] * DN_ALPHA + g2[j] * ys[rr][j];
+            layernorm_row(x, inp(C, I_LN2G) + l * DM, inp(C, I_LN2B) + l * DM, C.lane);
+            if (l == 3) { st_row((float*)inp(C, 36) + (size_t)(row - NCTX) * DM, C.lane, x); }
+            else { st_row(X + (size_t)row * DM, C.lane, x); f32x4 h[4]; modulate_row(x, modp(C, l + 1, m, 0), modp(C, l + 1, m, 1), C.lane, h); st_row_bf(H + (size_t)row * DM, C.lane, h); } }
+    }
+}
+
+DI void ph_gemm_bf16(int wave_s, unsigned char* ws0, const bf16_t* A, const bf16_t* Bt, int M, int N, int K, bf16_t* out, int ldc, int bias_idx) {
+    const Ctx C = make_ctx(ws0, wave_s); const float* bias = bias_idx >= 0 ? inp(C, bias_idx) : nullptr;
+    pg8::DenseOrder S; S.nN = N / 256; S.nunits = (M / 256) * S.nN; S.G = C.G; S.c = C.vcu; S.r0 = 0; S.step = 256u * (unsigned)K * 2u;
     pg8::EpiBf16 E{out, ldc, bias};
-    pg8::gemm_phase<pg8::EpiBf16, pg8::DenseOrder>(C.lds, C.tid, K, S, E);
-}
-DI void ph_gemm_wo(int wave_s, unsigned char* ws, const bf16_t* W, int r0, int bias_idx) {
-    const Ctx C = make_ctx(ws, wave_s); const float* bias = bias_idx >= 0 ? inp(C, bias_idx) : nullptr;
-    pg8::DenseOrder S; S.A = (const char*)((const bf16_t*)(ws + WS_O) + (size_t)r0 * DM); S.B = (const char*)W; S.nN = 4; S.nunits = ((NT - r0) / 256) * 4; S.G = C.G; S.c = C.vcu; S.r0 = r0; S.step = (size_t)256 * 1024 * 2;
+    pg8::gemm_phase<false, pg8::EpiBf16, pg8::DenseOrder>(C.lds, nullptr, nullptr, C.tid, K, pg8::make_rsrc(A), pg8::make_rsrc(Bt), S, E);
+}
+DI void ph_gemm_wo(int wave_s, unsigned char* ws0, const bf16_t* W, int r0, int bias_idx) {
+    const Ctx C = make_ctx(ws0, wave_s); unsigned char* ws = C.ws; const float* bias = bias_idx >= 0 ? inp(C, bias_idx) : nullptr;
+    pg8::DenseOrder S; S.nN = 4; S.nunits = ((NT - r0) / 256) * 4; S.G = C.G; S.c = C.vcu; S.r0 = r0; S.step = 256u * 1024u * 2u;
     pg8::EpiF32 E{(float*)(ws + WS_Y), DM, bias};
-    pg8::gemm_phase<pg8::EpiF32, pg8::DenseOrder>(C.lds, C.tid, 1024, S, E);
-}
-DI void ph_moe1(int wave_s, unsigned char* ws, int l) {
-    const Ctx C = make_ctx(ws, wave_s); const float* b_in = inp(C, I_BIN);
+    pg8::gemm_phase<false, pg8::EpiF32, pg8::DenseOrder>(C.lds, nullptr, nullptr, C.tid, 1024, pg8::make_rsrc((const bf16_t*)(ws + WS_O) + (size_t)r0 * DM), pg8::make_rsrc(W), S, E);
+}
+DI void ph_moe1(int wave_s, unsigned char* ws0, int l) {
+    const Ctx C = make_ctx(ws0, wave_s); unsigned char* ws = C.ws; const float* b_in = inp(C, I_BIN);
     moe_tables(C, l);
-    pg8::MoeOrder<3, 2048> S; S.A = (const char*)(ws + WS_HS); S.B = (const char*)(ws + WS_WIN) + (size_t)l * 32 * 2048 * 1024 * 2; S.misc = C.misc; S.G = C.G; S.c = C.vcu;
+    pg8::MoeOrder<3, 2048> S; S.misc = C.misc; S.G = C.G; S.c = C.vcu;
     pg8::EpiSwiglu E{(bf16_t*)(ws + WS_ACT), b_in + (size_t)l * 32 * 2048};
-    pg8::gemm_phase<pg8::EpiSwiglu, pg8::MoeOrder<3, 2048>>(C.lds, C.tid, 1024, S, E);
-}
-DI void ph_moe2(int wave_s, unsigned char* ws, int l) {
-    const Ctx C = make_ctx(ws, wave_s); const float* b_out = inp(C, I_BOUT);
+    pg8::gemm_phase<true, pg8::EpiSwiglu, pg8::MoeOrder<3, 2048>>(C.lds, (LAS int*)(C.lds + MISC_OFF) + MW_IDX, (const int*)(ws + WS_LIST), C.tid, 1024,
+        pg8::make_rsrc(ws + WS_H), pg8::make_rsrc(ws + WS_WIN + (size_t)l * 32 * 2048 * 1024 * 2), S, E);
+}
+DI void ph_moe2(int wave_s, unsigned char* ws0, int l) {
+    const Ctx C = make_ctx(ws0, wave_s); unsigned char* ws = C.ws; const float* b_out = inp(C, I_BOUT);
     moe_tables(C, l);
-    pg8::MoeOrder<2, 1024> S; S.A = (const char*)(ws + WS_ACT); S.B = (const char*)(ws + WS_WOUT) + (size_t)l * 32 * 1024 * 1024 * 2; S.misc = C.misc; S.G = C.G; S.c = C.vcu;
-    pg8::EpiMoe2 E{(bf16_t*)(ws + WS_YS), b_out + (size_t)l * 32 * 1024, (const float*)(ws + WS_GS)};
-    pg8::gemm_phase<pg8::EpiMoe2, pg8::MoeOrder<2, 1024>>(C.lds, C.tid, 1024, S, E);
+    pg8::MoeOrder<2, 1024> S; S.misc = C.misc; S.G = C.G; S.c = C.vcu;
+    pg8::EpiMoe2 E{(bf16_t*)(ws + WS_YS), b_out + (size_t)l * 32 * 1024, (const float*)(ws + WS_GATE), (const int*)(ws + WS_LIST)};
+    pg8::gemm_phase<false, pg8::EpiMoe2, pg8::MoeOrder<2, 1024>>(C.lds, nullptr, nullptr, C.tid, 1024,
+        pg8::make_rsrc(ws + WS_ACT), pg8::make_rsrc(ws + WS_WOUT + (size_t)l * 32 * 1024 * 1024 * 2), S, E);
 }
 
 constexpr int NPHASE = 2 + 11 * DEPTH;
@@ -945,20 +992,20 @@
 #define IN(k) (lo <= (k) && (k) < hi)
 #define SEAM(k) do { if ((k) + 1 < hi) xcd_barrier(bar); } while (0)
     bf16_t* wsm = (bf16_t*)(ws + WS_WSMALL);
-    if (IN(0)) { phase_prologue(wave_s, ws); SEAM(0); }
+    if (IN(0)) { PREP(0) phase_prologue(wave_s, ws); SEAM(0); }
     if (IN(1)) { phase_modh0(wave_s, ws); SEAM(1); }
     for (int l = 0; l < DEPTH; ++l) {
         const int pb = 2 + 11 * l;
         if (IN(pb + 0)) {
             const bf16_t* W = wsm + (l == 0 ? OFF_WQKV0 : l == 1 ? OFF_WQKV1 : l == 2 ? OFF_WA : OFF_WQKV3) / 2;
             const int N = l == 2 ? 768 : (l == 3 ? 3072 : 1536);
-            ph_gemm_bf16(wave_s, ws, (const bf16_t*)(ws + WS_H), W, NT, N, 1024, (bf16_t*)(ws + WS_RAW), N, l == 0 ? (int)I_WIN_BQKV : -1);
+            PREP(1) ph_gemm_bf16(wave_s, ws, (const bf16_t*)(ws + WS_H), W, NT, N, 1024, (bf16_t*)(ws + WS_RAW), N, l == 0 ? (int)I_WIN_BQKV : -1);
             SEAM(pb + 0);
         }
         if (IN(pb + 1)) { phase_post(wave_s, ws, l); SEAM(pb + 1); }
         if (l == 2) {
             if (IN(pb + 2)) {
-                for (int j = 0; j < 2; ++j)
+                PREP(1) for (int j = 0; j < 2; ++j)
                     ph_gemm_bf16(wave_s, ws, (const bf16_t*)(ws + (j == 0 ? WS_CQ : WS_CKV)), wsm + (j == 0 ? OFF_WQB : OFF_WKVB) / 2, NT, j == 0 ? 1536 : 2048, j == 0 ? 384 : 256,
                                  (bf16_t*)(ws + (j == 0 ? WS_Q2 : WS_KV2)), j == 0 ? 1536 : 2048, -1);
                 SEAM(pb + 2);
@@ -966,18 +1013,17 @@
             if (IN(pb + 3)) { phase_postb(wave_s, ws); SEAM(pb + 3); }
         }
         if (IN(pb + 4)) {
-            if (l == 0) ph_attn0(wave_s, ws); else if (l == 1) ph_attn1(wave_s, ws); else if (l == 2) ph_attn2(wave_s, ws); else ph_attn3(wave_s, ws);
+            PREP(2) if (l == 0) ph_attn0(wave_s, ws); else if (l == 1) ph_attn1(wave_s, ws); else if (l == 2) ph_attn2(wave_s, ws); else ph_attn3(wave_s, ws);
             SEAM(pb + 4);
         }
         if (IN(pb + 5)) {
             const bf16_t* W = wsm + (l == 0 ? OFF_WO0 : l == 1 ? OFF_WO1 : l == 2 ? OFF_WO2 : OFF_WO3) / 2;
-            ph_gemm_wo(wave_s, ws, W, l == 3 ? NCTX : 0, l == 0 ? (int)I_WIN_BO : -1);
+            PREP(3) ph_gemm_wo(wave_s, ws, W, l == 3 ? NCTX : 0, l == 0 ? (int)I_WIN_BO : -1);
             SEAM(pb + 5);
         }
         if (IN(pb + 6)) { phase_ln1(wave_s, ws, l); SEAM(pb + 6); }
-        if (IN(pb + 7)) { phase_perm(wave_s, ws, l); SEAM(pb + 7); }
-        if (IN(pb + 8)) { ph_moe1(wave_s, ws, l); SEAM(pb + 8); }
-        if (IN(pb + 9)) { ph_moe2(wave_s, ws, l); SEAM(pb + 9); }
+        if (IN(pb + 8)) { PREP(5) ph_moe1(wave_s, ws, l); SEAM(pb + 8); }
+        if (IN(pb + 9)) { PREP(6) ph_moe2(wave_s, ws, l); SEAM(pb + 9); }
         if (IN(pb + 10)) { phase_ln2(wave_s, ws, l); SEAM(pb + 10); }
     }
 #undef IN
```

After: 5.111 ms. 9.4% less time.
